# Kernel tuning notes

Hardware: AMD Instinct MI355X
Metric: run time of the kernel (lower is better)

The kernel has to match this reference:

```python
"""Hybrid bidirectional encoder trunk: 4 layers of [adaLN-modulated RMSNorm -> four parallel token mixers
(2-D neighbourhood attention, bidirectional HGRN2, chunked spatial-gating MLP, dilated sliding-window attention)
merged by per-channel sigmoid gates -> output projection] + [adaLN-modulated RMSNorm -> SwiGLU FFN], final RMSNorm.
The same parameters process two request groups:
  x_prompt (BATCH, SEQ, D_MODEL), c_prompt (BATCH, D_MODEL)        -> y_prompt (BATCH, SEQ, D_MODEL)
  x_sample (DEC_BATCH, DEC_SEQ, D_MODEL), c_sample (DEC_BATCH, D_MODEL) -> y_sample (DEC_BATCH, DEC_SEQ, D_MODEL)
"""
import jax, jax.numpy as jnp
from jax import lax
import numpy as np

D_MODEL = 1024
BATCH = 16
SEQ = 2048
DEPTH = 4
DEC_BATCH = 4
DEC_SEQ = 4096

GRID_W = 64
BRANCH_W = 256
N_BRANCH = 4
HEAD_DIM = 64
ATTN_SCALE = HEAD_DIM ** -0.5
NA_HEADS = BRANCH_W // HEAD_DIM
NA_KH = 8
NA_KW = 16
NA_QB = 16
NA_KSPAN = 32
HG_HEADS = 4
HG_DK = BRANCH_W // HG_HEADS
HG_CHUNK = 64
SG_GROUPS = 4
SG_CHUNK = 128
DIL_HEADS = BRANCH_W // HEAD_DIM
DIL_CONFIGS = ((128, 1), (512, 4), (2048, 16))
D_FF = -(-8 * D_MODEL // (3 * 256)) * 256
IN_SIZES = (3 * BRANCH_W,
            BRANCH_W, BRANCH_W, BRANCH_W, BRANCH_W, BRANCH_W,
            2 * BRANCH_W,
            3 * BRANCH_W)
IN_WIDTH = sum(IN_SIZES)
NEG = -1e30
EPS = 1e-6


def _rms_norm(x, g):
    xf = x.astype(jnp.float32)
    y = xf * lax.rsqrt(jnp.mean(xf * xf, axis=-1, keepdims=True) + EPS)
    return (y * g.astype(jnp.float32)).astype(x.dtype)


def _heads(t, n):
    return t.reshape(t.shape[0], t.shape[1], n, -1)


def _alibi_slopes(n):
    start = 2.0 ** (-8.0 / n)
    return np.array([start ** (h + 1) for h in range(n)], np.float32)


def _neighbourhood_attention(q, k, v, rpb):
    """q, k, v: (B, L, H, hd) raster order over a (ROWS, GRID_W) grid; rpb: (H, 2*NA_KH-1, 2*NA_KW-1)."""
    B, L, H, hd = q.shape
    rows = L // GRID_W
    kh = min(NA_KH, rows)
    ncb = GRID_W // NA_QB
    r = np.arange(rows)
    row_idx = np.clip(r - kh // 2, 0, rows - kh)[:, None] + np.arange(kh)[None, :]
    qcol = np.arange(GRID_W).reshape(ncb, NA_QB)
    col0 = np.clip(np.arange(ncb) * NA_QB - NA_KW // 2, 0, GRID_W - NA_KSPAN)
    col_idx = col0[:, None] + np.arange(NA_KSPAN)[None, :]
    win0 = np.clip(qcol - NA_KW // 2, 0, GRID_W - NA_KW)
    kc = col_idx[:, None, :]
    col_valid = (kc >= win0[..., None]) & (kc < win0[..., None] + NA_KW)
    row_off = row_idx - r[:, None] + NA_KH - 1
    col_off = np.clip(kc - qcol[..., None], -(NA_KW - 1), NA_KW - 1) + NA_KW - 1
    bias = rpb[:, row_off[:, None, None, :, None], col_off[None, :, :, None, :]]
    bias = jnp.where(col_valid[None, None, :, :, None, :], bias.astype(jnp.float32), NEG)
    qg = q.reshape(B, rows, ncb, NA_QB, H, hd)
    kg = k.reshape(B, rows, GRID_W, H, hd)[:, row_idx][:, :, :, col_idx]
    vg = v.reshape(B, rows, GRID_W, H, hd)[:, row_idx][:, :, :, col_idx]
    s = jnp.einsum('brnqhd,brknjhd->bhrnqkj', qg, kg, preferred_element_type=jnp.float32) * ATTN_SCALE + bias[None]
    p = jax.nn.softmax(s.reshape(B, H, rows, ncb, NA_QB, kh * NA_KSPAN), axis=-1).reshape(s.shape)
    o = jnp.einsum('bhrnqkj,brknjhd->brnqhd', p.astype(v.dtype), vg)
    return o.reshape(B, L, H, hd)


def _hgrn2_scan(q, k, logf, v):
    """Chunkwise S_t = diag(f_t) S_{t-1} + k_t v_t^T, o_t = S_t^T q_t. q, k, logf: (B, L, H, dk); v: (B, L, H, dv)."""
    B, L, H, dk = q.shape
    dv = v.shape[-1]
    C = HG_CHUNK
    nc = L // C

    def chunks(t):
        return t.reshape(B, nc, C, H, t.shape[-1]).transpose(1, 0, 3, 2, 4)

    qc, kc, gc, vc = chunks(q), chunks(k), chunks(logf), chunks(v)
    A = jnp.cumsum(gc, axis=3)
    lower = np.tril(np.ones((C, C), bool))[:, :, None]

    def step(S, inp):
        qi, ki, ai, vi = inp
        diff = ai[:, :, :, None, :] - ai[:, :, None, :, :]
        decay = jnp.where(lower, jnp.exp(jnp.where(lower, diff, 0.0)), 0.0)
        att = jnp.einsum('bhti,bhtsi,bhsi->bhts', qi, decay, ki)
        o = jnp.einsum('bhts,bhsj->bhtj', att, vi) + jnp.einsum('bhti,bhij->bhtj', qi * jnp.exp(ai), S)
        a_last = ai[:, :, -1, :]
        k_dec = ki * jnp.exp(a_last[:, :, None, :] - ai)
        S = S * jnp.exp(a_last)[..., None] + jnp.einsum('bhsi,bhsj->bhij', k_dec, vi)
        return S, o

    S0 = jnp.zeros((B, H, dk, dv), jnp.float32)
    _, o = lax.scan(step, S0, (qc, kc, A, vc))
    return o.transpose(1, 0, 3, 2, 4).reshape(B, L, H, dv)


def _hgrn2_bidirectional(f_fwd, f_bwd, q_pre, i_pre, g_pre, lb, gnorm):
    """lb: (2, HG_HEADS*HG_DK) per-direction lower bounds for this layer. Returns (B, L, BRANCH_W) float32."""
    B, L, _ = q_pre.shape
    f32 = jnp.float32
    q = jax.nn.silu(_heads(q_pre, HG_HEADS).astype(f32))
    v = _heads(i_pre, HG_HEADS).astype(f32)

    def gates(f_pre, lbd):
        x = _heads(f_pre, HG_HEADS).astype(f32)
        lbd = lbd.reshape(HG_HEADS, HG_DK)
        f = lbd + (1.0 - lbd) * jax.nn.sigmoid(x)
        kk = (1.0 - lbd) * jax.nn.sigmoid(-x)
        return kk, jnp.log(f)

    k_f, lf_f = gates(f_fwd, lb[0])
    k_b, lf_b = gates(f_bwd, lb[1])
    flip = lambda t: jnp.flip(t, axis=1)
    o = _hgrn2_scan(q, k_f, lf_f, v) + flip(_hgrn2_scan(flip(q), flip(k_b), flip(lf_b), flip(v)))
    o = o * lax.rsqrt(jnp.mean(o * o, axis=-1, keepdims=True) + EPS)
    return o.reshape(B, L, BRANCH_W) * gnorm.astype(f32) * jax.nn.silu(g_pre.astype(f32))


def _spatial_gating(uv, ln_g, ln_b, w_s, b_s):
    """uv: (B, L, 2*BRANCH_W); w_s: (SG_GROUPS, SG_CHUNK, SG_CHUNK); b_s: (SG_GROUPS, SG_CHUNK)."""
    B, L, _ = uv.shape
    z = jax.nn.gelu(uv.astype(jnp.float32))
    u, v = jnp.split(z, 2, axis=-1)
    mu = jnp.mean(v, axis=-1, keepdims=True)
    var = jnp.mean(jnp.square(v - mu), axis=-1, keepdims=True)
    v = (v - mu) * lax.rsqrt(var + EPS) * ln_g.astype(jnp.float32) + ln_b.astype(jnp.float32)
    v = v.reshape(B, L // SG_CHUNK, SG_CHUNK, SG_GROUPS, BRANCH_W // SG_GROUPS)
    mixed = jnp.einsum('gts,bnsgc->bntgc', w_s.astype(jnp.float32), v) + b_s.astype(jnp.float32).T[:, :, None]
    return u * mixed.reshape(B, L, BRANCH_W)


def _dilated_group(q, k, v, half, dil, slopes):
    """Centred dilated band: query t attends t + j*dil for |j*dil| <= half. Returns normalised out, row max, denominator."""
    B, L, H, hd = q.shape
    n = L // dil
    blk = half // dil
    nb = -(-n // blk)
    n_pad = nb * blk

    def to_classes(t):
        return t.reshape(B, n, dil, H, hd).transpose(0, 2, 3, 1, 4)

    pad_q = ((0, 0), (0, 0), (0, 0), (0, n_pad - n), (0, 0))
    pad_k = ((0, 0), (0, 0), (0, 0), (blk, n_pad - n + blk), (0, 0))
    qc = jnp.pad(to_classes(q), pad_q).reshape(B, dil, H, nb, blk, hd)

    def key_windows(t):
        tb = jnp.pad(to_classes(t), pad_k).reshape(B, dil, H, nb + 2, blk, hd)
        return jnp.concatenate([tb[:, :, :, :-2], tb[:, :, :, 1:-1], tb[:, :, :, 2:]], axis=4)

    kw, vw = key_windows(k), key_windows(v)
    qi = np.arange(n_pad).reshape(nb, blk)
    ki = (np.arange(nb)[:, None] - 1) * blk + np.arange(3 * blk)[None, :]
    step = ki[:, None, :] - qi[:, :, None]
    valid = (np.abs(step) <= blk) & (ki[:, None, :] >= 0) & (ki[:, None, :] < n)
    dist = (np.abs(step) * dil).astype(np.float32)
    bias = jnp.where(valid[None], -slopes[:, None, None, None] * dist[None], NEG)
    s = jnp.einsum('bchnqd,bchnkd->bchnqk', qc, kw, preferred_element_type=jnp.float32) * ATTN_SCALE + bias[None, None]
    m = jnp.max(s, axis=-1)
    e = jnp.exp(s - m[..., None])
    den = jnp.sum(e, axis=-1)
    o = jnp.einsum('bchnqk,bchnkd->bchnqd', e, vw.astype(jnp.float32)) / den[..., None]

    def from_classes(t):
        t = t.reshape(B, dil, H, n_pad, *t.shape[5:])[:, :, :, :n]
        t = jnp.moveaxis(t, 3, 1)
        return t.reshape(B, L, H, *t.shape[4:])

    return from_classes(o), from_classes(m), from_classes(den)


def _dilated_attention(q, k, v):
    slopes = jnp.asarray(_alibi_slopes(DIL_HEADS))
    outs, maxes, dens = [], [], []
    for window, dil in DIL_CONFIGS:
        o, m, d = _dilated_group(q, k, v, window // 2, dil, slopes)
        outs.append(o); maxes.append(m); dens.append(d)
    ms = jnp.stack(maxes)
    wts = jnp.stack(dens) * jnp.exp(ms - jnp.max(ms, axis=0))
    wts = wts / jnp.sum(wts, axis=0)
    return jnp.einsum('gblh,gblhd->blhd', wts, jnp.stack(outs))


def _token_mixer(h, w_in, w_gate, b_gate, w_branch, w_o, na_rpb, lb, hg_gnorm, sg_ln_g, sg_ln_b, sg_w, sg_b):
    B, L, _ = h.shape
    proj = h @ w_in
    cuts = [int(i) for i in np.cumsum(IN_SIZES)[:-1]]
    na_qkv, hg_ff, hg_fb, hg_q, hg_i, hg_g, sg_uv, dl_qkv = jnp.split(proj, cuts, axis=-1)
    nq, nk, nv = jnp.split(na_qkv, 3, axis=-1)
    y_na = _neighbourhood_attention(_heads(nq, NA_HEADS), _heads(nk, NA_HEADS), _heads(nv, NA_HEADS), na_rpb)
    y_hg = _hgrn2_bidirectional(hg_ff, hg_fb, hg_q, hg_i, hg_g, lb, hg_gnorm)
    y_sg = _spatial_gating(sg_uv, sg_ln_g, sg_ln_b, sg_w, sg_b)
    dq, dk, dv = jnp.split(dl_qkv, 3, axis=-1)
    y_dl = _dilated_attention(_heads(dq, DIL_HEADS), _heads(dk, DIL_HEADS), _heads(dv, DIL_HEADS))
    branches = (y_na.reshape(B, L, BRANCH_W), y_hg, y_sg, y_dl.reshape(B, L, BRANCH_W))
    merged = jnp.zeros_like(h)
    for bi in range(N_BRANCH):
        gate = jax.nn.sigmoid(h @ w_gate[bi] + b_gate[bi])
        merged = merged + gate * (branches[bi].astype(h.dtype) @ w_branch[bi])
    return merged @ w_o


def _swiglu(h, wg, wu, wd):
    return (jax.nn.silu(h @ wg) * (h @ wu)) @ wd


def _trunk(x, c, w_ada, b_ada, g_norm_mix, g_norm_ffn, w_in, w_gate, b_gate, w_branch, w_o,
           na_rpb, hg_lb, hg_gnorm, sg_ln_g, sg_ln_b, sg_w, sg_b, w_ffn_gate, w_ffn_up, w_ffn_down, g_final):
    lb_soft = jax.nn.softmax(hg_lb.astype(jnp.float32), axis=1)
    lower_bounds = jnp.cumsum(lb_soft, axis=1) - lb_soft[:, :1]
    cs = jax.nn.silu(c)
    for l in range(DEPTH):
        mod = cs @ w_ada[l] + b_ada[l]
        sh1, sc1, g1, sh2, sc2, g2 = [m[:, None, :] for m in jnp.split(mod, 6, axis=-1)]
        h = _rms_norm(x, g_norm_mix[l]) * (1 + sc1) + sh1
        y = _token_mixer(h, w_in[l], w_gate[l], b_gate[l], w_branch[l], w_o[l], na_rpb[l], lower_bounds[:, l],
                         hg_gnorm[l], sg_ln_g[l], sg_ln_b[l], sg_w[l], sg_b[l])
        x = x + (g1 * y).astype(x.dtype)
        h = _rms_norm(x, g_norm_ffn[l]) * (1 + sc2) + sh2
        x = x + (g2 * _swiglu(h, w_ffn_gate[l], w_ffn_up[l], w_ffn_down[l])).astype(x.dtype)
    return _rms_norm(x, g_final)


def setup_inputs(seed: int = 0) -> dict:
    key = jax.random.key(seed)
    ks = jax.random.split(key, 32)
    nrm = lambda i, shape, s: jax.random.normal(ks[i], shape, jnp.float32) * s
    D = D_MODEL
    return {
        "x_prompt": nrm(0, (BATCH, SEQ, D), 1.0),
        "x_sample": nrm(1, (DEC_BATCH, DEC_SEQ, D), 1.0),
        "c_prompt": nrm(2, (BATCH, D), 1.0),
        "c_sample": nrm(3, (DEC_BATCH, D), 1.0),
        "w_ada": nrm(4, (DEPTH, D, 6 * D), 0.5 * D ** -0.5),
        "b_ada": nrm(5, (DEPTH, 6 * D), 0.01),
        "g_norm_mix": 1.0 + nrm(6, (DEPTH, D), 0.1),
        "g_norm_ffn": 1.0 + nrm(7, (DEPTH, D), 0.1),
        "w_in": nrm(8, (DEPTH, D, IN_WIDTH), D ** -0.5),
        "w_gate": nrm(9, (DEPTH, N_BRANCH, D, D), D ** -0.5),
        "b_gate": nrm(10, (DEPTH, N_BRANCH, D), 0.01),
        "w_branch": nrm(11, (DEPTH, N_BRANCH, BRANCH_W, D), BRANCH_W ** -0.5),
        "w_o": nrm(12, (DEPTH, D, D), D ** -0.5),
        "na_rpb": nrm(13, (DEPTH, NA_HEADS, 2 * NA_KH - 1, 2 * NA_KW - 1), 0.2),
        "hg_lb": nrm(14, (2, DEPTH, HG_HEADS * HG_DK), 1.0),
        "hg_gnorm": 1.0 + nrm(15, (DEPTH, BRANCH_W), 0.1),
        "sg_ln_g": 1.0 + nrm(16, (DEPTH, BRANCH_W), 0.1),
        "sg_ln_b": nrm(17, (DEPTH, BRANCH_W), 0.01),
        "sg_w": nrm(18, (DEPTH, SG_GROUPS, SG_CHUNK, SG_CHUNK), SG_CHUNK ** -0.5),
        "sg_b": 1.0 + nrm(19, (DEPTH, SG_GROUPS, SG_CHUNK), 0.02),
        "w_ffn_gate": nrm(20, (DEPTH, D, D_FF), D ** -0.5),
        "w_ffn_up": nrm(21, (DEPTH, D, D_FF), D ** -0.5),
        "w_ffn_down": nrm(22, (DEPTH, D_FF, D), D_FF ** -0.5),
        "g_final": 1.0 + nrm(23, (D,), 0.1),
    }


def reference(x_prompt, x_sample, c_prompt, c_sample, w_ada, b_ada, g_norm_mix, g_norm_ffn, w_in, w_gate, b_gate,
              w_branch, w_o, na_rpb, hg_lb, hg_gnorm, sg_ln_g, sg_ln_b, sg_w, sg_b, w_ffn_gate, w_ffn_up,
              w_ffn_down, g_final):
    params = (w_ada, b_ada, g_norm_mix, g_norm_ffn, w_in, w_gate, b_gate, w_branch, w_o, na_rpb, hg_lb, hg_gnorm,
              sg_ln_g, sg_ln_b, sg_w, sg_b, w_ffn_gate, w_ffn_up, w_ffn_down, g_final)
    y_prompt = _trunk(x_prompt, c_prompt, *params)
    y_sample = _trunk(x_sample, c_sample, *params)
    return (y_prompt, y_sample)
```

## Files before the change

kernel.hip:

```cpp
#include <hip/hip_runtime.h>
#include <hip/hip_cooperative_groups.h>
#include <cstdio>
#include <cstdint>
namespace cg = cooperative_groups;

#define LAS __attribute__((address_space(3)))
typedef unsigned short bf16_t;
typedef short bf16x8 __attribute__((ext_vector_type(8)));
typedef float f32x4 __attribute__((ext_vector_type(4)));
typedef unsigned u32x4 __attribute__((ext_vector_type(4)));
typedef unsigned u32x2 __attribute__((ext_vector_type(2)));

constexpr int DM = 1024, TC = 16384, NCHUNK = 3, NIN = 3328, DFF = 2816, NLAYER = 4, NB = 20;
constexpr int P_NAQ = 0, P_NAK = 256, P_NAV = 512, P_FF = 768, P_FB = 1024, P_HQ = 1280, P_HI = 1536, P_HGATE = 1792, P_SU = 2048, P_SV = 2304, P_DQ = 2560, P_DK = 2816, P_DV = 3072;
constexpr float EPSV = 1e-6f;
constexpr int LDS_BYTES = 147456;
constexpr int NTHR = 512;

constexpr size_t OFF_CTL = 0;
constexpr size_t OFF_MOD = 16384;
constexpr size_t SZ_MOD = (size_t)NB * NLAYER * 6144 * 4;
constexpr size_t OFF_MODP = OFF_MOD + SZ_MOD;
constexpr size_t OFF_WIN = OFF_MODP + 8 * SZ_MOD;
constexpr size_t OFF_WG = OFF_WIN + (size_t)NLAYER * NIN * DM * 2;
constexpr size_t OFF_WB = OFF_WG + (size_t)NLAYER * 4 * DM * DM * 2;
constexpr size_t OFF_WO = OFF_WB + (size_t)NLAYER * DM * DM * 2;
constexpr size_t OFF_WGU = OFF_WO + (size_t)NLAYER * DM * DM * 2;
constexpr size_t OFF_WD = OFF_WGU + (size_t)NLAYER * 2 * DFF * DM * 2;
constexpr size_t OFF_SGW = OFF_WD + (size_t)NLAYER * DM * DFF * 2;
constexpr size_t OFF_H = OFF_SGW + (size_t)NLAYER * 4 * 128 * 128 * 2;
constexpr size_t OFF_P = OFF_H + (size_t)TC * DM * 2;
constexpr size_t OFF_BR = OFF_P + (size_t)TC * NIN * 2;
constexpr size_t OFF_MG = OFF_BR + (size_t)TC * DM * 2;
constexpr size_t OFF_HGST = OFF_MG + (size_t)TC * DM * 2;
constexpr size_t OFF_HGD = OFF_HGST + (size_t)256 * 8 * 4096 * 4;
constexpr size_t WS_END = OFF_HGD + (size_t)256 * 8 * 64 * 4;
constexpr size_t MERGE_SCR_PER_BLOCK = 131072 + 262144;

struct Params {
    const float* in[24];
    float* out;
    unsigned char* ws;
};

__device__ __forceinline__ unsigned pk2(float lo, float hi) { unsigned r; asm("v_cvt_pk_bf16_f32 %0, %1, %2" : "=v"(r) : "v"(lo), "v"(hi)); return r; }
__device__ __forceinline__ bf16_t f2bf(float f) { return (bf16_t)(pk2(f, 0.f) & 0xffffu); }
__device__ __forceinline__ float bf2f(unsigned b) { return __uint_as_float(b << 16); }
__device__ __forceinline__ float bflo(unsigned w) { return __uint_as_float(w << 16); }
__device__ __forceinline__ float bfhi(unsigned w) { return __uint_as_float(w & 0xffff0000u); }
__device__ __forceinline__ float sigmoidf_(float x) { return 1.f / (1.f + __expf(-x)); }
__device__ __forceinline__ float siluf_(float x) { return x * sigmoidf_(x); }
__device__ __forceinline__ float gelu_tanh(float x) { return x * sigmoidf_(1.5957691216f * (x + 0.044715f * x * x * x)); }
__device__ __forceinline__ float wave_sum(float v) {
#pragma unroll
    for (int o = 1; o < 64; o <<= 1) v += __shfl_xor(v, o);
    return v;
}
__device__ __forceinline__ int opaque_tid() { int t = threadIdx.x; asm volatile("" : "+v"(t)); return t; }
#define MFMA16(a, b, c) __builtin_amdgcn_mfma_f32_16x16x32_bf16((a), (b), (c), 0, 0, 0)

__device__ __forceinline__ int chunk_L(int ck) { return ck < 2 ? 2048 : 4096; }
__device__ __forceinline__ int chunk_bbase(int ck) { return ck * 8; }

namespace pg8 {
constexpr int BM = 256, BK = 64, HALF = 128, HTB = HALF * BK * 2, STAGE_BYTES = 8 * HTB, NXCD = 8, WGM = 8;
__host__ __device__ __forceinline__ int lds_byte(int r, int c) { const int st = (r >> 4) * 2 + (c >> 5), rr = r & 15, cc = c & 31, ob = rr * 64 + cc * 2; return st * 1024 + (ob ^ (((ob >> 9) & 1) << 5)); }
__host__ __device__ __forceinline__ void stage_rc(int b, int& R, int& C) { const int st = b / 1024, sb = b % 1024, swz = sb ^ (((sb >> 9) & 1) << 5); R = (st >> 1) * 16 + swz / 64; C = (st & 1) * 32 + (swz % 64) / 2; }
__host__ __device__ __forceinline__ int perm32(int rho) { const int n = rho >> 4, i = rho & 15; return 8 * (i >> 2) + 4 * n + (i & 3); }

struct Unit { const char* a; const char* b; int nt; int pm, pn, kind; };

struct TileOrder {
    int nM, nN, nwg, G, c;
    __device__ __forceinline__ void init(int nM_, int nN_, int G_, int c_) { nM = nM_; nN = nN_; nwg = nM * nN; G = G_; c = c_; }
    __device__ __forceinline__ bool tile(int i, int& pm, int& pn) const {
        const long L = (long)i * G + c; if (L >= nwg) return false;
        int wgid = (int)L; { const int q = nwg / NXCD, r = nwg % NXCD, xcd = wgid % NXCD, off = wgid / NXCD; wgid = (xcd < r ? xcd * (q + 1) : r * (q + 1) + (xcd - r) * q) + off; }
        const int nig = WGM * nN, gid = wgid / nig, fm = gid * WGM, gsz = (nM - fm) < WGM ? (nM - fm) : WGM;
        pm = fm + ((wgid % nig) % gsz); pn = (wgid % nig) / gsz; return true;
    }
};

template <class Epi, class Sched>
__device__ __forceinline__ void gemm_phase(LAS unsigned char* lds, const int lda, const int ldb, const Sched& S, const Epi& E) {
    const int tid = opaque_tid(), wid = __builtin_amdgcn_readfirstlane(tid >> 6), lane = tid & 63, wr = wid >> 2, wc = wid & 3, fr = lane & 15, fq = lane >> 4;
    unsigned voffA[2], voffB[2];
#pragma unroll
    for (int i = 0; i < 2; ++i) { int R, C; stage_rc(tid * 16 + i * 8192, R, C); const int Rb = Epi::PERM ? ((R & ~31) + perm32(R & 31)) : R;
        voffA[i] = (unsigned)(R * lda + C) * 2u; voffB[i] = (unsigned)(Rb * ldb + C) * 2u; }
    const size_t kstep = (size_t)(BK * 2);
    const size_t hstepA = (size_t)HALF * lda * 2, hstepB = (size_t)HALF * ldb * 2;
    const unsigned ldsw = (unsigned)wid * 1024u;
    const int aoff = lds_byte(wr * 64 + fr, fq * 8), boff = lds_byte(wc * 32 + fr, fq * 8);
#define PG8_SA(b, h) (((b) * 2 + (h)) * HTB)
#define PG8_SB(b, h) ((4 + (b) * 2 + (h)) * HTB)
#define PG8_STAGE(bufoff, gbase, voff) do { _Pragma("unroll") for (int _i = 0; _i < 2; ++_i) \
        __builtin_amdgcn_global_load_lds((const unsigned*)((const char*)(gbase) + (voff)[_i]), (LAS unsigned*)(lds + (bufoff) + ldsw + _i * 8192), 16, 0, 0); } while (0)
#define PG8_LDA(dst, b, h) do { _Pragma("unroll") for (int m = 0; m < 4; ++m) _Pragma("unroll") for (int k = 0; k < 2; ++k) dst[m][k] = *(const LAS bf16x8*)(lds + PG8_SA(b, h) + aoff + m * 2048 + k * 1024); } while (0)
#define PG8_LDB(dst, b, h) do { _Pragma("unroll") for (int n = 0; n < 2; ++n) _Pragma("unroll") for (int k = 0; k < 2; ++k) dst[n][k] = *(const LAS bf16x8*)(lds + PG8_SB(b, h) + boff + n * 2048 + k * 1024); } while (0)
#define PG8_MMA(ai, bj, At, Bt) do { __builtin_amdgcn_s_setprio(1); _Pragma("unroll") for (int m = 0; m < 4; ++m) _Pragma("unroll") for (int n = 0; n < 2; ++n) _Pragma("unroll") for (int k = 0; k < 2; ++k) \
        acc[ai][bj][m][n] = __builtin_amdgcn_mfma_f32_16x16x32_bf16(Bt[n][k], At[m][k], acc[ai][bj][m][n], 0, 0, 0); __builtin_amdgcn_s_setprio(0); } while (0)
#define PG8_WAIT_V(n) asm volatile("s_waitcnt vmcnt(" #n ")" ::: "memory")
#define PG8_WAIT_L(n) asm volatile("s_waitcnt lgkmcnt(" #n ")" ::: "memory")
#define PG8_BAR __builtin_amdgcn_s_barrier()
#define PG8_SCHED __builtin_amdgcn_sched_barrier(0)
    Unit cur, nxt; int ui = 0;
    if (!S.next(0, cur)) return;
    f32x4 acc[2][2][4][2];
#pragma unroll
    for (int a = 0; a < 2; ++a)
#pragma unroll
        for (int b = 0; b < 2; ++b)
#pragma unroll
            for (int m = 0; m < 4; ++m)
#pragma unroll
                for (int n = 0; n < 2; ++n) acc[a][b][m][n] = (f32x4){0.f, 0.f, 0.f, 0.f};
    bf16x8 At[4][2], B0[2][2], B1[2][2];
    const char* cA = cur.a; const char* cB = cur.b;
    PG8_STAGE(PG8_SB(0, 0), cB, voffB); PG8_STAGE(PG8_SA(0, 0), cA, voffA); PG8_STAGE(PG8_SB(0, 1), cB + hstepB, voffB); PG8_STAGE(PG8_SA(0, 1), cA + hstepA, voffA);
    if (wr == 1) PG8_BAR;
    PG8_WAIT_V(4); PG8_BAR;
    PG8_STAGE(PG8_SB(1, 0), cB + kstep, voffB); PG8_STAGE(PG8_SA(1, 0), cA + kstep, voffA); PG8_STAGE(PG8_SB(1, 1), cB + hstepB + kstep, voffB);
    PG8_WAIT_V(6); PG8_BAR;
    for (;;) {
        const bool has_next = S.next(ui + 1, nxt);
        const char* nA = has_next ? nxt.a : cA; const char* nB = has_next ? nxt.b : cB;
        const int nt = cur.nt;
        for (int t = 0; t < nt; t += 2) {
            const bool last = (t == nt - 2);
            const char* a1 = cA + (size_t)(t + 1) * kstep;
            const char* a2 = last ? nA : cA + (size_t)(t + 2) * kstep; const char* b2 = last ? nB : cB + (size_t)(t + 2) * kstep;
            const char* a3 = a2 + kstep; const char* b3 = b2 + kstep;
            PG8_LDB(B0, 0, 0); PG8_SCHED; PG8_LDA(At, 0, 0); PG8_STAGE(PG8_SA(1, 1), a1 + hstepA, voffA);
            PG8_WAIT_L(8); PG8_BAR; PG8_WAIT_L(0); PG8_MMA(0, 0, At, B0); PG8_BAR; PG8_SCHED;
            PG8_LDB(B1, 0, 1); PG8_STAGE(PG8_SB(0, 0), b2, voffB);
            PG8_BAR; PG8_WAIT_L(0); PG8_MMA(0, 1, At, B1); PG8_BAR;
            PG8_LDA(At, 0, 1); PG8_STAGE(PG8_SA(0, 0), a2, voffA);
            PG8_BAR; PG8_WAIT_L(0); PG8_MMA(1, 0, At, B0); PG8_BAR; PG8_SCHED;
            PG8_STAGE(PG8_SB(0, 1), b2 + hstepB, voffB);
            PG8_WAIT_V(6); PG8_BAR; PG8_MMA(1, 1, At, B1); PG8_BAR;
            PG8_LDB(B0, 1, 0); PG8_SCHED; PG8_LDA(At, 1, 0); PG8_STAGE(PG8_SA(0, 1), a2 + hstepA, voffA);
            PG8_WAIT_L(8); PG8_BAR; PG8_WAIT_L(0); PG8_MMA(0, 0, At, B0); PG8_BAR; PG8_SCHED;
            PG8_LDB(B1, 1, 1); PG8_STAGE(PG8_SB(1, 0), b3, voffB);
            PG8_BAR; PG8_WAIT_L(0); PG8_MMA(0, 1, At, B1); PG8_BAR;
            PG8_LDA(At, 1, 1); PG8_STAGE(PG8_SA(1, 0), a3, voffA);
            PG8_BAR; PG8_WAIT_L(0); PG8_MMA(1, 0, At, B0); PG8_BAR; PG8_SCHED;
            PG8_STAGE(PG8_SB(1, 1), b3 + hstepB, voffB);
            PG8_WAIT_V(6); PG8_BAR; PG8_MMA(1, 1, At, B1); PG8_BAR;
        }
        E(acc, cur, wr, wc, fr, fq);
        if (!has_next) break;
#pragma unroll
        for (int a = 0; a < 2; ++a)
#pragma unroll
            for (int b = 0; b < 2; ++b)
#pragma unroll
                for (int m = 0; m < 4; ++m)
#pragma unroll
                    for (int n = 0; n < 2; ++n) acc[a][b][m][n] = (f32x4){0.f, 0.f, 0.f, 0.f};
        cur = nxt; cA = nA; cB = nB; ++ui;
    }
    PG8_WAIT_V(0);
    if (wr == 0) PG8_BAR;
    PG8_BAR;
#undef PG8_SA
#undef PG8_SB
#undef PG8_STAGE
#undef PG8_LDA
#undef PG8_LDB
#undef PG8_MMA
#undef PG8_WAIT_V
#undef PG8_WAIT_L
#undef PG8_BAR
#undef PG8_SCHED
}
}
using pg8::Unit;

struct SchedStd {
    pg8::TileOrder to; const char* A; const char* B; size_t atile, btile; int nt;
    __device__ __forceinline__ bool next(int i, Unit& u) const {
        int pm, pn; if (!to.tile(i, pm, pn)) return false;
        u.pm = pm; u.pn = pn; u.kind = 0; u.nt = nt; u.a = A + (size_t)pm * atile; u.b = B + (size_t)pn * btile; return true;
    }
};
struct SchedMerge {
    pg8::TileOrder to; const char* H; const char* BR; const char* WG; const char* WB;
    __device__ __forceinline__ bool next(int i, Unit& u) const {
        int pm, pn; if (!to.tile(i >> 3, pm, pn)) return false;
        const int sub = i & 7, bi = sub >> 1;
        u.pm = pm; u.pn = pn; u.kind = sub;
        if (sub & 1) { u.nt = 16; u.a = H + (size_t)pm * (256 * DM * 2); u.b = WG + (size_t)bi * (DM * DM * 2) + (size_t)pn * (256 * DM * 2); }
        else { u.nt = 4; u.a = BR + (size_t)pm * (256 * DM * 2) + bi * 512; u.b = WB + (size_t)pn * (256 * DM * 2) + bi * 512; }
        return true;
    }
};

struct EpiProj {
    static constexpr bool PERM = true;
    bf16_t* O; int ldc;
    __device__ __forceinline__ void operator()(const f32x4 (&acc)[2][2][4][2], const Unit& u, int wr, int wc, int fr, int fq) const {
        const int row0 = u.pm * 256 + wr * 64 + fr, col0 = u.pn * 256 + wc * 32 + 8 * fq;
#pragma unroll
        for (int ai = 0; ai < 2; ++ai)
#pragma unroll
            for (int m = 0; m < 4; ++m) { bf16_t* rowp = O + (size_t)(row0 + ai * 128 + m * 16) * ldc + col0;
#pragma unroll
                for (int bj = 0; bj < 2; ++bj) { const f32x4 v0 = acc[ai][bj][m][0], v1 = acc[ai][bj][m][1];
                    u32x4 o; o.x = pk2(v0[0], v0[1]); o.y = pk2(v0[2], v0[3]); o.z = pk2(v1[0], v1[1]); o.w = pk2(v1[2], v1[3]);
                    *(u32x4*)(rowp + bj * 128) = o; } }
    }
};
struct EpiAct {
    static constexpr bool PERM = true;
    bf16_t* O;
    __device__ __forceinline__ void operator()(const f32x4 (&acc)[2][2][4][2], const Unit& u, int wr, int wc, int fr, int fq) const {
        const int row0 = u.pm * 256 + wr * 64 + fr, col0 = u.pn * 128 + wc * 32 + 8 * fq;
#pragma unroll
        for (int ai = 0; ai < 2; ++ai)
#pragma unroll
            for (int m = 0; m < 4; ++m) { bf16_t* rowp = O + (size_t)(row0 + ai * 128 + m * 16) * DFF + col0;
                float r[8];
#pragma unroll
                for (int n = 0; n < 2; ++n)
#pragma unroll
                    for (int j = 0; j < 4; ++j) { const float g = acc[ai][0][m][n][j], up = acc[ai][1][m][n][j]; r[n * 4 + j] = siluf_(g) * up; }
                u32x4 o; o.x = pk2(r[0], r[1]); o.y = pk2(r[2], r[3]); o.z = pk2(r[4], r[5]); o.w = pk2(r[6], r[7]);
                *(u32x4*)rowp = o; }
    }
};
struct EpiRes {
    static constexpr bool PERM = false;
    float* X; const float* gm; int L; int bbase;
    __device__ __forceinline__ void operator()(const f32x4 (&acc)[2][2][4][2], const Unit& u, int wr, int wc, int fr, int fq) const {
        const int row0 = u.pm * 256 + wr * 64 + fr, col0 = u.pn * 256 + wc * 32 + 4 * fq;
        const int b = bbase + (u.pm * 256) / L;
        const float* g = gm + (size_t)b * (NLAYER * 6144) + col0;
        f32x4 gv[2][2];
#pragma unroll
        for (int bj = 0; bj < 2; ++bj)
#pragma unroll
            for (int n = 0; n < 2; ++n) gv[bj][n] = *(const f32x4*)(g + bj * 128 + n * 16);
#pragma unroll
        for (int ai = 0; ai < 2; ++ai)
#pragma unroll
            for (int m = 0; m < 4; ++m) { float* rowp = X + (size_t)(row0 + ai * 128 + m * 16) * DM + col0;
#pragma unroll
                for (int bj = 0; bj < 2; ++bj)
#pragma unroll
                    for (int n = 0; n < 2; ++n) { f32x4* p = (f32x4*)(rowp + bj * 128 + n * 16); const f32x4 x = *p; *p = x + gv[bj][n] * acc[ai][bj][m][n]; } }
    }
};
struct EpiMerge {
    static constexpr bool PERM = true;
    bf16_t* MG; const float* bgate;
    unsigned char* scr;
    __device__ __forceinline__ void operator()(const f32x4 (&acc)[2][2][4][2], const Unit& u, int wr, int wc, int fr, int fq) const {
        const int tid = opaque_tid(), bi = u.kind >> 1;
        unsigned char* pbp = scr + tid * 16;
        unsigned char* pmp = scr + 131072 + tid * 16;
        if ((u.kind & 1) == 0) {
#pragma unroll
            for (int bj = 0; bj < 2; ++bj)
#pragma unroll
                for (int ai = 0; ai < 2; ++ai)
#pragma unroll
                    for (int m = 0; m < 4; ++m) { const f32x4 v0 = acc[ai][bj][m][0], v1 = acc[ai][bj][m][1];
                        u32x4 o; o.x = pk2(v0[0], v0[1]); o.y = pk2(v0[2], v0[3]); o.z = pk2(v1[0], v1[1]); o.w = pk2(v1[2], v1[3]);
                        *(u32x4*)pbp = o; pbp += 8192; asm volatile("" : "+v"(pbp)); }
        } else {
            const int row0 = u.pm * 256 + wr * 64 + fr, col0 = u.pn * 256 + wc * 32 + 8 * fq;
            const float* bg = bgate + bi * DM + col0;
            bf16_t* mgp = MG + (size_t)row0 * DM + col0;
#pragma unroll
            for (int bj = 0; bj < 2; ++bj) {
                const f32x4 b0 = *(const f32x4*)(bg + bj * 128), b1 = *(const f32x4*)(bg + bj * 128 + 4);
#pragma unroll
                for (int ai = 0; ai < 2; ++ai)
#pragma unroll
                    for (int m = 0; m < 4; ++m) {
                        const u32x4 pv = *(const u32x4*)pbp; pbp += 8192; asm volatile("" : "+v"(pbp));
                        const f32x4 a0 = acc[ai][bj][m][0] + b0, a1 = acc[ai][bj][m][1] + b1;
                        f32x4 r0, r1;
                        r0[0] = sigmoidf_(a0[0]) * bflo(pv.x); r0[1] = sigmoidf_(a0[1]) * bfhi(pv.x); r0[2] = sigmoidf_(a0[2]) * bflo(pv.y); r0[3] = sigmoidf_(a0[3]) * bfhi(pv.y);
                        r1[0] = sigmoidf_(a1[0]) * bflo(pv.z); r1[1] = sigmoidf_(a1[1]) * bfhi(pv.z); r1[2] = sigmoidf_(a1[2]) * bflo(pv.w); r1[3] = sigmoidf_(a1[3]) * bfhi(pv.w);
                        if (bi > 0) { r0 += *(const f32x4*)pmp; r1 += *(const f32x4*)(pmp + 8192); }
                        if (bi < 3) { *(f32x4*)pmp = r0; *(f32x4*)(pmp + 8192) = r1; }
                        else { u32x4 o; o.x = pk2(r0[0], r0[1]); o.y = pk2(r0[2], r0[3]); o.z = pk2(r1[0], r1[1]); o.w = pk2(r1[2], r1[3]);
                            bf16_t* q = mgp + (size_t)(ai * 128 + m * 16) * DM + bj * 128; asm volatile("" : "+v"(q));
                            *(u32x4*)q = o; }
                        pmp += 16384; asm volatile("" : "+v"(pmp)); }
            }
        }
    }
};

__device__ __forceinline__ void transpose_item(const float* W, int N, int k0, int n0, bf16_t* dst  , int ldwt, LAS float* scr, int lane) {
#pragma unroll 8
    for (int i = 0; i < 32; ++i) { const int kk = 2 * i + (lane >> 5); scr[kk * 33 + (lane & 31)] = W[(size_t)(k0 + kk) * N + n0 + (lane & 31)]; }
    __builtin_amdgcn_wave_barrier();
    const int c = lane & 7;
#pragma unroll
    for (int j = 0; j < 4; ++j) { const int n = (lane >> 3) + 8 * j; const LAS float* s = scr + (8 * c) * 33 + n;
        u32x4 o; o.x = pk2(s[0 * 33], s[1 * 33]); o.y = pk2(s[2 * 33], s[3 * 33]); o.z = pk2(s[4 * 33], s[5 * 33]); o.w = pk2(s[6 * 33], s[7 * 33]);
        *(u32x4*)(dst + (size_t)n * ldwt + 8 * c) = o; }
    __builtin_amdgcn_wave_barrier();
}

__device__ __forceinline__ void phase_prologue(const Params& p, LAS unsigned char* lds) {
    const int tid = opaque_tid(), lane = tid & 63, wave = tid >> 6;
    unsigned char* ws = p.ws;
    {
        LAS float* scr = (LAS float*)(lds + wave * 8704);
        const int gw = blockIdx.x * 8 + wave, NGW = gridDim.x * 8;
        constexpr int I_IN = 16 * (NIN / 32), I_G = 4 * 16 * 32, I_B = 4 * 4 * 32, I_O = 16 * 32, I_F = 16 * (DFF / 32), I_D = (DFF / 64) * 32;
        constexpr int PER_LAYER = I_IN + I_G + I_B + I_O + 2 * I_F + I_D;
        for (int it = gw; it < NLAYER * PER_LAYER; it += NGW) {
            const int l = it / PER_LAYER; int r = it % PER_LAYER;
            if (r < I_IN) { const int nb = r % (NIN / 32), kb = r / (NIN / 32);
                transpose_item(p.in[8] + (size_t)l * DM * NIN, NIN, 64 * kb, 32 * nb, (bf16_t*)(ws + OFF_WIN) + ((size_t)l * NIN + 32 * nb) * DM + 64 * kb, DM, scr, lane); continue; }
            r -= I_IN;
            if (r < I_G) { const int bi = r / 512, rr = r % 512, nb = rr % 32, kb = rr / 32;
                transpose_item(p.in[9] + ((size_t)l * 4 + bi) * DM * DM, DM, 64 * kb, 32 * nb, (bf16_t*)(ws + OFF_WG) + (((size_t)l * 4 + bi) * DM + 32 * nb) * DM + 64 * kb, DM, scr, lane); continue; }
            r -= I_G;
            if (r < I_B) { const int bi = r / 128, rr = r % 128, nb = rr % 32, kb = rr / 32;
                transpose_item(p.in[11] + ((size_t)l * 4 + bi) * 256 * DM, DM, 64 * kb, 32 * nb, (bf16_t*)(ws + OFF_WB) + ((size_t)l * DM + 32 * nb) * DM + bi * 256 + 64 * kb, DM, scr, lane); continue; }
            r -= I_B;
            if (r < I_O) { const int nb = r % 32, kb = r / 32;
                transpose_item(p.in[12] + (size_t)l * DM * DM, DM, 64 * kb, 32 * nb, (bf16_t*)(ws + OFF_WO) + ((size_t)l * DM + 32 * nb) * DM + 64 * kb, DM, scr, lane); continue; }
            r -= I_O;
            if (r < 2 * I_F) { const int which = r / I_F, rr = r % I_F, nb = rr % (DFF / 32), kb = rr / (DFF / 32);
                const int n0 = 32 * nb, row = (n0 >> 7) * 256 + (n0 & 127) + which * 128;
                transpose_item(p.in[which ? 21 : 20] + (size_t)l * DM * DFF, DFF, 64 * kb, n0, (bf16_t*)(ws + OFF_WGU) + ((size_t)l * 2 * DFF + row) * DM + 64 * kb, DM, scr, lane); continue; }
            r -= 2 * I_F;
            { const int nb = r % 32, kb = r / 32;
                transpose_item(p.in[22] + (size_t)l * DFF * DM, DM, 64 * kb, 32 * nb, (bf16_t*)(ws + OFF_WD) + ((size_t)l * DM + 32 * nb) * DFF + 64 * kb, DFF, scr, lane); }
        }
    }
    {
        const float* src = p.in[18]; bf16_t* dst = (bf16_t*)(ws + OFF_SGW);
        for (int i = blockIdx.x * NTHR + tid; i < NLAYER * 4 * 128 * 128 / 4; i += gridDim.x * NTHR) {
            const f32x4 v = *(const f32x4*)(src + 4 * (size_t)i); u32x2 o; o.x = pk2(v[0], v[1]); o.y = pk2(v[2], v[3]); *(u32x2*)(dst + 4 * (size_t)i) = o; }
    }
    __syncthreads();
    {
        LAS float* cs = (LAS float*)lds;
        float* modp = (float*)(ws + OFF_MODP);
        for (int it = blockIdx.x; it < NLAYER * 12 * 8; it += gridDim.x) {
            const int ks = it & 7, nb = (it >> 3) % 12, l = it / 96;
            __syncthreads();
            for (int e = tid; e < 128 * NB; e += NTHR) { const int kk = e / NB, b = e % NB;
                const float c = b < 16 ? p.in[2][b * DM + 128 * ks + kk] : p.in[3][(b - 16) * DM + 128 * ks + kk];
                cs[kk * NB + b] = siluf_(c); }
            __syncthreads();
            const int n = nb * 512 + tid;
            const float* w = p.in[4] + ((size_t)l * DM + 128 * ks) * 6144 + n;
            float a[NB];
#pragma unroll
            for (int b = 0; b < NB; ++b) a[b] = 0.f;
#pragma unroll 4
            for (int kk = 0; kk < 128; ++kk) { const float wv = w[(size_t)kk * 6144];
#pragma unroll
                for (int b4 = 0; b4 < NB / 4; ++b4) { const f32x4 c4 = *(const LAS f32x4*)(cs + kk * NB + 4 * b4);
                    a[4 * b4 + 0] += c4[0] * wv; a[4 * b4 + 1] += c4[1] * wv; a[4 * b4 + 2] += c4[2] * wv; a[4 * b4 + 3] += c4[3] * wv; } }
#pragma unroll
            for (int b = 0; b < NB; ++b) modp[(((size_t)ks * NB + b) * NLAYER + l) * 6144 + n] = a[b];
        }
    }
}
__device__ __forceinline__ void phase_mod_reduce(const Params& p) {
    const float* modp = (const float*)(p.ws + OFF_MODP); float* mod = (float*)(p.ws + OFF_MOD);
    constexpr int NMOD = NB * NLAYER * 6144;
    for (int i = blockIdx.x * NTHR + opaque_tid(); i < NMOD; i += gridDim.x * NTHR) {
        const int n = i % 6144, l = (i / 6144) % NLAYER;
        float s = p.in[5][l * 6144 + n];
#pragma unroll
        for (int ks = 0; ks < 8; ++ks) s += modp[(size_t)ks * NMOD + i];
        mod[i] = s;
    }
}

__device__ __forceinline__ void phase_norm_mod(const float* xsrc, float* copy_to, bf16_t* H, const float* g, const float* mod_sh, const float* mod_sc, int L, int bbase) {
    const int tid = opaque_tid(), lane = tid & 63, gw = blockIdx.x * 8 + (tid >> 6), NGW = gridDim.x * 8;
    for (int row = gw; row < TC; row += NGW) {
        const int b = bbase + row / L;
        const f32x4* xr = (const f32x4*)(xsrc + (size_t)row * DM) + lane;
        f32x4 v[4]; float s = 0.f;
#pragma unroll
        for (int j = 0; j < 4; ++j) { v[j] = xr[64 * j]; s += (v[j][0] * v[j][0] + v[j][1] * v[j][1]) + (v[j][2] * v[j][2] + v[j][3] * v[j][3]); }
        const float rstd = rsqrtf(wave_sum(s) * (1.f / DM) + EPSV);
        if (copy_to) { f32x4* cr = (f32x4*)(copy_to + (size_t)row * DM) + lane;
#pragma unroll
            for (int j = 0; j < 4; ++j) cr[64 * j] = v[j]; }
        const f32x4* gr = (const f32x4*)g + lane;
        const f32x4* shr = (const f32x4*)(mod_sh + (size_t)b * (NLAYER * 6144)) + lane;
        const f32x4* scr = (const f32x4*)(mod_sc + (size_t)b * (NLAYER * 6144)) + lane;
        u32x2* o = (u32x2*)(H + (size_t)row * DM) + lane;
#pragma unroll
        for (int j = 0; j < 4; ++j) { const f32x4 gg = gr[64 * j], sh = shr[64 * j], sc = scr[64 * j];
            const f32x4 y = v[j] * rstd * gg * (sc + 1.f) + sh;
            u32x2 w; w.x = pk2(y[0], y[1]); w.y = pk2(y[2], y[3]); o[64 * j] = w; }
    }
}
__device__ __forceinline__ void phase_final_norm(float* X, const float* g) {
    const int tid = opaque_tid(), lane = tid & 63, gw = blockIdx.x * 8 + (tid >> 6), NGW = gridDim.x * 8;
    for (int row = gw; row < TC; row += NGW) {
        f32x4* xr = (f32x4*)(X + (size_t)row * DM) + lane;
        f32x4 v[4]; float s = 0.f;
#pragma unroll
        for (int j = 0; j < 4; ++j) { v[j] = xr[64 * j]; s += (v[j][0] * v[j][0] + v[j][1] * v[j][1]) + (v[j][2] * v[j][2] + v[j][3] * v[j][3]); }
        const float rstd = rsqrtf(wave_sum(s) * (1.f / DM) + EPSV);
        const f32x4* gr = (const f32x4*)g + lane;
#pragma unroll
        for (int j = 0; j < 4; ++j) xr[64 * j] = v[j] * rstd * gr[64 * j];
    }
}

struct AttnState { f32x4 o[4]; float m, l; };
constexpr int VT_LD = 40;
constexpr int VT_BYTES = 64 * VT_LD * 2;
struct KVRegs { bf16x8 k[2][2]; u32x4 v[4]; };
template <class TokK, class TokV>
__device__ __forceinline__ void kv_load(KVRegs& kv, const bf16_t* P, int kcol, int vcol, int lane, int fq, const TokK& tok_k, const TokV& tok_v) {
#pragma unroll
    for (int t = 0; t < 2; ++t) { const bf16_t* kp = P + (size_t)tok_k(t) * NIN + kcol + 8 * fq; kv.k[t][0] = *(const bf16x8*)kp; kv.k[t][1] = *(const bf16x8*)(kp + 32); }
#pragma unroll
    for (int i = 0; i < 4; ++i) { const int pc = lane + 64 * i, key = pc >> 3, ch = pc & 7; kv.v[i] = *(const u32x4*)(P + (size_t)tok_v(key) * NIN + vcol + 8 * ch); }
}
__device__ __forceinline__ void attn_stage_v(LAS bf16_t* vt, const KVRegs& kv, int lane) {
#pragma unroll
    for (int i = 0; i < 4; ++i) { const int pc = lane + 64 * i, key = pc >> 3, ch = pc & 7;
        const u32x4 v = kv.v[i];
        const int slot = 8 * ((key & 15) >> 2) + 4 * (key >> 4) + (key & 3);
        LAS bf16_t* d = vt + ch * VT_LD + slot;
        d[0 * 8 * VT_LD] = (bf16_t)(v.x & 0xffffu); d[1 * 8 * VT_LD] = (bf16_t)(v.x >> 16);
        d[2 * 8 * VT_LD] = (bf16_t)(v.y & 0xffffu); d[3 * 8 * VT_LD] = (bf16_t)(v.y >> 16);
        d[4 * 8 * VT_LD] = (bf16_t)(v.z & 0xffffu); d[5 * 8 * VT_LD] = (bf16_t)(v.z >> 16);
        d[6 * 8 * VT_LD] = (bf16_t)(v.w & 0xffffu); d[7 * 8 * VT_LD] = (bf16_t)(v.w >> 16); }
}
__device__ __forceinline__ void attn_update(AttnState& st, const float (&s)[2][4], const bool (&valid)[2][4], LAS bf16_t* vt, int fr, int fq) {
    float mx = fmaxf(fmaxf(fmaxf(s[0][0], s[0][1]), fmaxf(s[0][2], s[0][3])), fmaxf(fmaxf(s[1][0], s[1][1]), fmaxf(s[1][2], s[1][3])));
    mx = fmaxf(mx, __shfl_xor(mx, 16)); mx = fmaxf(mx, __shfl_xor(mx, 32));
    const float mn = fmaxf(st.m, mx), alpha = __expf(st.m - mn);
    float pv[2][4]; float ps = 0.f;
#pragma unroll
    for (int t = 0; t < 2; ++t)
#pragma unroll
        for (int r = 0; r < 4; ++r) { pv[t][r] = valid[t][r] ? __expf(s[t][r] - mn) : 0.f; ps += pv[t][r]; }
    st.m = mn; st.l = st.l * alpha + ps;
    union { bf16x8 v; unsigned u[4]; } pf;
    pf.u[0] = pk2(pv[0][0], pv[0][1]); pf.u[1] = pk2(pv[0][2], pv[0][3]); pf.u[2] = pk2(pv[1][0], pv[1][1]); pf.u[3] = pk2(pv[1][2], pv[1][3]);
    __builtin_amdgcn_wave_barrier();
#pragma unroll
    for (int dt = 0; dt < 4; ++dt) {
        const bf16x8 vf = *(const LAS bf16x8*)(vt + ((fr & 7) * 8 + 2 * dt + (fr >> 3)) * VT_LD + 8 * fq);
        st.o[dt] = st.o[dt] * alpha;
        st.o[dt] = MFMA16(vf, pf.v, st.o[dt]);
    }
    __builtin_amdgcn_wave_barrier();
}

__device__ __forceinline__ void na_item(int item, const bf16_t* P, bf16_t* BR, const float* rpb  , int L, LAS unsigned char* lds) {
    const int tid = opaque_tid(), lane = tid & 63, wave = tid >> 6, fr = lane & 15, fq = lane >> 4;
    const int rr = item >> 1, h = (item & 1) * 2 + (wave >> 2), n = wave & 3;
    const int rows = L >> 6, seq = rr / rows, r = rr % rows, seqbase = seq * L;
    const int r0 = min(max(r - 4, 0), rows - 8);
    LAS bf16_t* vt = (LAS bf16_t*)(lds + wave * VT_BYTES);
    const int qtok = seqbase + r * 64 + 16 * n + fr;
    bf16x8 qf[2];
#pragma unroll
    for (int ks = 0; ks < 2; ++ks) qf[ks] = *(const bf16x8*)(P + (size_t)qtok * NIN + P_NAQ + 64 * h + 32 * ks + 8 * fq);
    const int col0 = min(max(16 * n - 8, 0), 32), qcol = 16 * n + fr, win0 = min(max(qcol - 8, 0), 48);
    AttnState st;
#pragma unroll
    for (int dt = 0; dt < 4; ++dt) st.o[dt] = (f32x4){0.f, 0.f, 0.f, 0.f};
    st.m = -1e30f; st.l = 0.f;
    const float* rp = rpb + h * (15 * 31);
    KVRegs cur;
    { const int rowtok = seqbase + r0 * 64 + col0; kv_load(cur, P, P_NAK + 64 * h, P_NAV + 64 * h, lane, fq, [&](int t) { return rowtok + 16 * t + fr; }, [&](int key) { return rowtok + key; }); }
#pragma unroll 2
    for (int kr = 0; kr < 8; ++kr) {
        const int krow = r0 + kr;
        KVRegs nxt;
        { const int rowtok = seqbase + min(krow + 1, r0 + 7) * 64 + col0;
          kv_load(nxt, P, P_NAK + 64 * h, P_NAV + 64 * h, lane, fq, [&](int t) { return rowtok + 16 * t + fr; }, [&](int key) { return rowtok + key; }); }
        const float* rrow = rp + (krow - r + 7) * 31;
        float bias[2][4]; bool valid[2][4];
#pragma unroll
        for (int t = 0; t < 2; ++t)
#pragma unroll
            for (int g = 0; g < 4; ++g) { const int kc = col0 + 16 * t + 4 * fq + g; valid[t][g] = (kc >= win0) && (kc < win0 + 16);
                bias[t][g] = rrow[min(max(kc - qcol + 15, 0), 30)]; }
        attn_stage_v(vt, cur, lane);
        f32x4 sacc[2];
#pragma unroll
        for (int t = 0; t < 2; ++t) { sacc[t] = (f32x4){0.f, 0.f, 0.f, 0.f};
#pragma unroll
            for (int ks = 0; ks < 2; ++ks) sacc[t] = MFMA16(cur.k[t][ks], qf[ks], sacc[t]); }
        float s[2][4];
#pragma unroll
        for (int t = 0; t < 2; ++t)
#pragma unroll
            for (int g = 0; g < 4; ++g) s[t][g] = valid[t][g] ? sacc[t][g] * 0.125f + bias[t][g] : -1e30f;
        attn_update(st, s, valid, vt, fr, fq);
        cur = nxt;
    }
    float l = st.l; l += __shfl_xor(l, 16); l += __shfl_xor(l, 32);
    const float inv = 1.f / l;
    bf16_t* orow = BR + (size_t)qtok * DM + 0 + 64 * h + 4 * fq;
#pragma unroll
    for (int dt = 0; dt < 4; ++dt) { u32x2 o; o.x = pk2(st.o[dt][0] * inv, st.o[dt][1] * inv); o.y = pk2(st.o[dt][2] * inv, st.o[dt][3] * inv); *(u32x2*)(orow + 16 * dt) = o; }
}

constexpr int DL_OLD = 68;
constexpr int DL_O_OFF = 8 * VT_BYTES;
constexpr int DL_M_OFF = DL_O_OFF + 256 * DL_OLD * 4;
constexpr int DL_L_OFF = DL_M_OFF + 1024;
__device__ __forceinline__ void dl_item(int item, const bf16_t* P, bf16_t* BR, int L, LAS unsigned char* lds) {
    const int tid = opaque_tid(), lane = tid & 63, wave = tid >> 6, fr = lane & 15, fq = lane >> 4;
    const int sp = item >> 2, h = item & 3;
    const int t0 = sp * 256, seq = t0 / L, seqbase = seq * L, p0 = t0 - seqbase;
    LAS bf16_t* vt = (LAS bf16_t*)(lds + wave * VT_BYTES);
    LAS float* OL = (LAS float*)(lds + DL_O_OFF); LAS float* ML = (LAS float*)(lds + DL_M_OFF); LAS float* LL = (LAS float*)(lds + DL_L_OFF);
    __syncthreads();
    for (int e = tid; e < 256 * DL_OLD; e += NTHR) OL[e] = 0.f;
    if (tid < 256) { ML[tid] = -1e30f; LL[tid] = 0.f; }
    __syncthreads();
    const float slope = (h == 0) ? 0.25f : (h == 1) ? 0.0625f : (h == 2) ? 0.015625f : 0.00390625f;
    for (int cfg = 0; cfg < 3; ++cfg) {
        const int dsh = 2 * cfg, dil = 1 << dsh, n = L >> dsh;
        for (int qi = 0; qi < 2; ++qi) {
            const int qt = 2 * wave + qi;
            const int r = (cfg == 0) ? 0 : (cfg == 1) ? (qt >> 2) : qt;
            const int sub = (cfg == 0) ? qt : (cfg == 1) ? (qt & 3) : 0;
            const int j0 = (p0 >> dsh) + 16 * sub, qj = j0 + fr;
            const int qtok = seqbase + (qj << dsh) + r;
            bf16x8 qf[2];
#pragma unroll
            for (int ks = 0; ks < 2; ++ks) qf[ks] = *(const bf16x8*)(P + (size_t)qtok * NIN + P_DQ + 64 * h + 32 * ks + 8 * fq);
            AttnState st;
#pragma unroll
            for (int dt = 0; dt < 4; ++dt) st.o[dt] = (f32x4){0.f, 0.f, 0.f, 0.f};
            st.m = -1e30f; st.l = 0.f;
            int s_lo = 0, s_hi = 5;
            while (s_lo < 5 && j0 - 64 + 32 * s_lo + 32 <= 0) ++s_lo;
            while (s_hi > s_lo && j0 - 64 + 32 * (s_hi - 1) >= n) --s_hi;
            KVRegs cur;
            { const int kb = j0 - 64 + 32 * s_lo;
              kv_load(cur, P, P_DK + 64 * h, P_DV + 64 * h, lane, fq, [&](int t) { const int kj = min(max(kb + 16 * t + fr, 0), n - 1); return seqbase + (kj << dsh) + r; },
                      [&](int key) { const int kj = min(max(kb + key, 0), n - 1); return seqbase + (kj << dsh) + r; }); }
            for (int sx = s_lo; sx < s_hi; ++sx) {
                const int kb = j0 - 64 + 32 * sx;
                KVRegs nxt;
                { const int kb2 = j0 - 64 + 32 * min(sx + 1, s_hi - 1);
                  kv_load(nxt, P, P_DK + 64 * h, P_DV + 64 * h, lane, fq, [&](int t) { const int kj = min(max(kb2 + 16 * t + fr, 0), n - 1); return seqbase + (kj << dsh) + r; },
                          [&](int key) { const int kj = min(max(kb2 + key, 0), n - 1); return seqbase + (kj << dsh) + r; }); }
                attn_stage_v(vt, cur, lane);
                f32x4 sacc[2];
#pragma unroll
                for (int t = 0; t < 2; ++t) { sacc[t] = (f32x4){0.f, 0.f, 0.f, 0.f};
#pragma unroll
                    for (int ks = 0; ks < 2; ++ks) sacc[t] = MFMA16(cur.k[t][ks], qf[ks], sacc[t]); }
                float s[2][4]; bool valid[2][4];
#pragma unroll
                for (int t = 0; t < 2; ++t)
#pragma unroll
                    for (int g = 0; g < 4; ++g) { const int kj = kb + 16 * t + 4 * fq + g; const int dist = abs(kj - qj);
                        const bool v = (dist <= 64) && (kj >= 0) && (kj < n);
                        valid[t][g] = v; s[t][g] = v ? sacc[t][g] * 0.125f - slope * (float)(dist << dsh) : -1e30f; }
                attn_update(st, s, valid, vt, fr, fq);
                cur = nxt;
            }
            float l = st.l; l += __shfl_xor(l, 16); l += __shfl_xor(l, 32);
            const int ql = ((16 * sub + fr) << dsh) + r;
            const float mo = ML[ql], lo = LL[ql], mn = fmaxf(mo, st.m), a = __expf(mo - mn), b = __expf(st.m - mn);
            LAS float* orow = OL + ql * DL_OLD + 4 * fq;
#pragma unroll
            for (int dt = 0; dt < 4; ++dt) { f32x4 ov = *(LAS f32x4*)(orow + 16 * dt); ov = ov * a + st.o[dt] * b; *(LAS f32x4*)(orow + 16 * dt) = ov; }
            __builtin_amdgcn_wave_barrier();
            if (fq == 0) { ML[ql] = mn; LL[ql] = lo * a + l * b; }
        }
        __syncthreads();
    }
    for (int e = tid; e < 256 * 8; e += NTHR) { const int ql = e >> 3, c8 = e & 7;
        const float inv = 1.f / LL[ql]; const LAS float* orow = OL + ql * DL_OLD + 8 * c8;
        const f32x4 a = *(const LAS f32x4*)orow, b = *(const LAS f32x4*)(orow + 4);
        u32x4 o; o.x = pk2(a[0] * inv, a[1] * inv); o.y = pk2(a[2] * inv, a[3] * inv); o.z = pk2(b[0] * inv, b[1] * inv); o.w = pk2(b[2] * inv, b[3] * inv);
        *(u32x4*)(BR + (size_t)(t0 + ql) * DM + 768 + 64 * h + 8 * c8) = o; }
}

constexpr int SG_WLD = 136, SG_VLD = 136;
constexpr int SG_V_OFF = 128 * SG_WLD * 2;
__device__ __forceinline__ void sg_item(int item, const bf16_t* P, bf16_t* BR, const bf16_t* sgw  , const float* ln_g, const float* ln_b, const float* sgb  , LAS unsigned char* lds) {
    const int tid = opaque_tid(), lane = tid & 63, wave = tid >> 6, fr = lane & 15, fq = lane >> 4;
    const int nc = item >> 2, g = item & 3, t0 = nc * 128;
    LAS bf16_t* WL = (LAS bf16_t*)lds; LAS bf16_t* VT = (LAS bf16_t*)(lds + SG_V_OFF);
    __syncthreads();
    for (int e = tid; e < 128 * 16; e += NTHR) { const int row = e >> 4, c8 = e & 15;
        *(LAS u32x4*)(WL + row * SG_WLD + 8 * c8) = *(const u32x4*)(sgw + ((size_t)g * 128 + row) * 128 + 8 * c8); }
    {
        const int s = tid >> 2, qd = tid & 3;
        const bf16_t* vp = P + (size_t)(t0 + s) * NIN + P_SV + 64 * qd;
        float sum = 0.f, sq = 0.f;
#pragma unroll
        for (int i = 0; i < 8; ++i) { const u32x4 w = *(const u32x4*)(vp + 8 * i);
            const unsigned ww[4] = {w.x, w.y, w.z, w.w};
#pragma unroll
            for (int j = 0; j < 4; ++j) { const float a = gelu_tanh(bflo(ww[j])), b = gelu_tanh(bfhi(ww[j])); sum += a + b; sq += a * a + b * b; } }
        sum += __shfl_xor(sum, 1); sum += __shfl_xor(sum, 2); sq += __shfl_xor(sq, 1); sq += __shfl_xor(sq, 2);
        const float mean = sum * (1.f / 256.f), var = fmaxf(sq * (1.f / 256.f) - mean * mean, 0.f), rstd = rsqrtf(var + EPSV);
        const bf16_t* gp = P + (size_t)(t0 + s) * NIN + P_SV + 64 * g + 16 * qd;
#pragma unroll
        for (int i = 0; i < 2; ++i) { const u32x4 w = *(const u32x4*)(gp + 8 * i);
            const unsigned ww[4] = {w.x, w.y, w.z, w.w};
#pragma unroll
            for (int j = 0; j < 4; ++j) {
                const int c = 16 * qd + 8 * i + 2 * j, ch = 64 * g + c;
                const float a = (gelu_tanh(bflo(ww[j])) - mean) * rstd * ln_g[ch] + ln_b[ch], b = (gelu_tanh(bfhi(ww[j])) - mean) * rstd * ln_g[ch + 1] + ln_b[ch + 1];
                VT[c * SG_VLD + s] = f2bf(a); VT[(c + 1) * SG_VLD + s] = f2bf(b); } }
    }
    __syncthreads();
    f32x4 acc[4];
#pragma unroll
    for (int ni = 0; ni < 4; ++ni) acc[ni] = (f32x4){0.f, 0.f, 0.f, 0.f};
#pragma unroll
    for (int ks = 0; ks < 4; ++ks) { const bf16x8 a = *(const LAS bf16x8*)(WL + (16 * wave + fr) * SG_WLD + 32 * ks + 8 * fq);
#pragma unroll
        for (int ni = 0; ni < 4; ++ni) { const bf16x8 b = *(const LAS bf16x8*)(VT + (16 * ni + fr) * SG_VLD + 32 * ks + 8 * fq); acc[ni] = MFMA16(a, b, acc[ni]); } }
#pragma unroll
    for (int reg = 0; reg < 4; ++reg) { const int t = 16 * wave + 4 * fq + reg; const float bs = sgb[g * 128 + t];
        const bf16_t* up = P + (size_t)(t0 + t) * NIN + P_SU + 64 * g; bf16_t* op = BR + (size_t)(t0 + t) * DM + 512 + 64 * g;
#pragma unroll
        for (int ni = 0; ni < 4; ++ni) { const int c = 16 * ni + fr; const float u = gelu_tanh(bf2f(up[c])); op[c] = f2bf(u * (acc[ni][reg] + bs)); } }
}

constexpr int HG_LF_OFF = 0;
constexpr int HG_T_OFF = 32768;
constexpr int HG_TLD = 72, HG_TB = 64 * HG_TLD * 2;
__device__ __forceinline__ float hg_lb(const float* hg_lb_in, int dir, int l, int ch) {
    const float* q = hg_lb_in + (size_t)dir * NLAYER * 256 + ch;
    const float a0 = q[0], a1 = q[256], a2 = q[512], a3 = q[768];
    const float mx = fmaxf(fmaxf(a0, a1), fmaxf(a2, a3));
    const float e0 = __expf(a0 - mx), e1 = __expf(a1 - mx), e2 = __expf(a2 - mx), e3 = __expf(a3 - mx);
    const float num = (l >= 1 ? e1 : 0.f) + (l >= 2 ? e2 : 0.f) + (l >= 3 ? e3 : 0.f);
    return num / (e0 + e1 + e2 + e3);
}
constexpr int HG_TOT_OFF = HG_T_OFF + 10 * HG_TB;
constexpr int HG_LB_OFF = HG_TOT_OFF + 2048;
__device__ __forceinline__ void hg_front(const bf16_t* P, int t0, int h, int l, const float* hg_lb_in, LAS unsigned char* lds) {
    const int tid = opaque_tid();
    LAS float* LF = (LAS float*)(lds + HG_LF_OFF); LAS float* TOT = (LAS float*)(lds + HG_TOT_OFF); LAS float* LBS = (LAS float*)(lds + HG_LB_OFF);
    if (tid < 128) LBS[tid] = hg_lb(hg_lb_in, tid >> 6, l, 64 * h + (tid & 63));
    __syncthreads();
    {
        const int s = tid >> 3, i0 = 8 * (tid & 7);
#pragma unroll
        for (int dir = 0; dir < 2; ++dir) {
            const u32x4 w = *(const u32x4*)(P + (size_t)(t0 + s) * NIN + (dir ? P_FB : P_FF) + 64 * h + i0);
            const unsigned ww[4] = {w.x, w.y, w.z, w.w};
#pragma unroll
            for (int j = 0; j < 4; ++j) {
                const float lb0 = LBS[dir * 64 + i0 + 2 * j], lb1 = LBS[dir * 64 + i0 + 2 * j + 1];
                const float f0 = lb0 + (1.f - lb0) * sigmoidf_(bflo(ww[j])), f1 = lb1 + (1.f - lb1) * sigmoidf_(bfhi(ww[j]));
                LF[dir * 4096 + s * 64 + i0 + 2 * j] = __logf(f0); LF[dir * 4096 + s * 64 + i0 + 2 * j + 1] = __logf(f1); }
        }
    }
    __syncthreads();
    {
        const int dir = tid >> 8, seg = (tid >> 6) & 3, i = tid & 63;
        LAS float* a = LF + dir * 4096 + i;
        float r[16]; float run = 0.f;
#pragma unroll
        for (int k = 0; k < 16; ++k) { const int sidx = dir ? (16 * seg + 15 - k) : (16 * seg + k); run += a[sidx * 64]; r[k] = run; }
        TOT[(dir * 4 + seg) * 64 + i] = run;
        __syncthreads();
        float off = 0.f;
#pragma unroll
        for (int q = 0; q < 4; ++q) { const float tq = TOT[(dir * 4 + q) * 64 + i]; off += (dir ? (q > seg) : (q < seg)) ? tq : 0.f; }
#pragma unroll
        for (int k = 0; k < 16; ++k) { const int sidx = dir ? (16 * seg + 15 - k) : (16 * seg + k); a[sidx * 64] = r[k] + off; }
    }
    __syncthreads();
}
__device__ __forceinline__ float hg_kk(LAS unsigned char* lds, int dir, int i, float x) { const float lb = ((LAS float*)(lds + HG_LB_OFF))[dir * 64 + i]; return (1.f - lb) * sigmoidf_(-x); }

__device__ __forceinline__ void hgA_item(int item, const bf16_t* P, float* HGST, float* HGD, int l, const float* hg_lb_in, LAS unsigned char* lds) {
    const int tid = opaque_tid(), lane = tid & 63, wave = tid >> 6, fr = lane & 15, fq = lane >> 4;
    const int cc = item >> 2, h = item & 3, t0 = cc * 64;
    __syncthreads();
    hg_front(P, t0, h, l, hg_lb_in, lds);
    LAS float* LF = (LAS float*)(lds + HG_LF_OFF);
    LAS bf16_t* KD0 = (LAS bf16_t*)(lds + HG_T_OFF); LAS bf16_t* KD1 = (LAS bf16_t*)(lds + HG_T_OFF + HG_TB); LAS bf16_t* VT = (LAS bf16_t*)(lds + HG_T_OFF + 2 * HG_TB);
    {
        const int s = tid >> 3, i0 = 8 * (tid & 7);
#pragma unroll
        for (int dir = 0; dir < 2; ++dir) {
            const u32x4 w = *(const u32x4*)(P + (size_t)(t0 + s) * NIN + (dir ? P_FB : P_FF) + 64 * h + i0);
            const unsigned ww[4] = {w.x, w.y, w.z, w.w};
            LAS bf16_t* KD = dir ? KD1 : KD0; const LAS float* A = LF + dir * 4096; const int slast = dir ? 0 : 63;
#pragma unroll
            for (int j = 0; j < 8; ++j) { const int i = i0 + j; const float x = (j & 1) ? bfhi(ww[j >> 1]) : bflo(ww[j >> 1]);
                const float kd = hg_kk(lds, dir, i, x) * __expf(A[slast * 64 + i] - A[s * 64 + i]);
                KD[i * HG_TLD + s] = f2bf(kd); }
        }
        const u32x4 w = *(const u32x4*)(P + (size_t)(t0 + s) * NIN + P_HI + 64 * h + i0);
        const unsigned ww[4] = {w.x, w.y, w.z, w.w};
#pragma unroll
        for (int j = 0; j < 8; ++j) VT[(i0 + j) * HG_TLD + s] = (bf16_t)((j & 1) ? (ww[j >> 1] >> 16) : (ww[j >> 1] & 0xffffu));
        if (tid < 128) { const int dir = tid >> 6, i = tid & 63; HGD[((size_t)(cc * 4 + h) * 2 + dir) * 64 + i] = __expf(LF[dir * 4096 + (dir ? 0 : 63) * 64 + i]); }
    }
    __syncthreads();
    {
        const int dir = wave >> 2, mt = wave & 3; const LAS bf16_t* KD = dir ? KD1 : KD0;
        f32x4 acc[4];
#pragma unroll
        for (int ni = 0; ni < 4; ++ni) acc[ni] = (f32x4){0.f, 0.f, 0.f, 0.f};
#pragma unroll
        for (int ks = 0; ks < 2; ++ks) { const bf16x8 a = *(const LAS bf16x8*)(VT + (16 * mt + fr) * HG_TLD + 32 * ks + 8 * fq);
#pragma unroll
            for (int ni = 0; ni < 4; ++ni) { const bf16x8 b = *(const LAS bf16x8*)(KD + (16 * ni + fr) * HG_TLD + 32 * ks + 8 * fq); acc[ni] = MFMA16(a, b, acc[ni]); } }
        float* dst = HGST + ((size_t)(cc * 4 + h) * 2 + dir) * 4096;
#pragma unroll
        for (int ni = 0; ni < 4; ++ni)
#pragma unroll
            for (int reg = 0; reg < 4; ++reg) dst[(16 * mt + 4 * fq + reg) * 64 + 16 * ni + fr] = acc[ni][reg];
    }
}
__device__ __forceinline__ void hgB_phase(float* HGST, const float* HGD, int L) {
    const int ncs = L >> 6, nseq = TC / L, total = nseq * 8 * 4096;
    for (int e = blockIdx.x * NTHR + opaque_tid(); e < total; e += gridDim.x * NTHR) {
        const int ji = e & 4095, dir = (e >> 12) & 1, h = (e >> 13) & 3, seq = e >> 15, i = ji & 63;
        float S = 0.f;
        for (int c0 = 0; c0 < ncs; c0 += 8) {
            float u[8], d[8];
#pragma unroll
            for (int k = 0; k < 8; ++k) { const int cc = seq * ncs + (dir ? (ncs - 1 - (c0 + k)) : (c0 + k)); const size_t o = ((size_t)(cc * 4 + h) * 2 + dir);
                u[k] = HGST[o * 4096 + ji]; d[k] = HGD[o * 64 + i]; }
#pragma unroll
            for (int k = 0; k < 8; ++k) { const int cc = seq * ncs + (dir ? (ncs - 1 - (c0 + k)) : (c0 + k)); const size_t o = ((size_t)(cc * 4 + h) * 2 + dir);
                HGST[o * 4096 + ji] = S; S = S * d[k] + u[k]; }
        }
    }
}
__device__ __forceinline__ void hgC_item(int item, const bf16_t* P, bf16_t* BR, const float* HGST, int l, const float* hg_lb_in, const float* gnorm  , LAS unsigned char* lds) {
    const int tid = opaque_tid(), lane = tid & 63, wave = tid >> 6, fr = lane & 15, fq = lane >> 4;
    const int cc = item >> 2, h = item & 3, t0 = cc * 64;
    __syncthreads();
    hg_front(P, t0, h, l, hg_lb_in, lds);
    LAS float* LF = (LAS float*)(lds + HG_LF_OFF);
#define HGT(k) ((LAS bf16_t*)(lds + HG_T_OFF + (k) * HG_TB))
    {
        const int s = tid >> 3, i0 = 8 * (tid & 7);
        const u32x4 wq = *(const u32x4*)(P + (size_t)(t0 + s) * NIN + P_HQ + 64 * h + i0);
        const unsigned wqq[4] = {wq.x, wq.y, wq.z, wq.w};
#pragma unroll
        for (int dir = 0; dir < 2; ++dir) {
            const u32x4 w = *(const u32x4*)(P + (size_t)(t0 + s) * NIN + (dir ? P_FB : P_FF) + 64 * h + i0);
            const unsigned ww[4] = {w.x, w.y, w.z, w.w};
            const LAS float* A = LF + dir * 4096;
            u32x4 oq, ok, oe; unsigned* oqp = (unsigned*)&oq; unsigned* okp = (unsigned*)&ok; unsigned* oep = (unsigned*)&oe;
#pragma unroll
            for (int j2 = 0; j2 < 4; ++j2) { float qt[2], kt[2], qe[2];
#pragma unroll
                for (int e = 0; e < 2; ++e) { const int i = i0 + 2 * j2 + e; const float x = e ? bfhi(ww[j2]) : bflo(ww[j2]); const float qs = siluf_(e ? bfhi(wqq[j2]) : bflo(wqq[j2]));
                    const float a = A[s * 64 + i], ref = A[32 * 64 + i];
                    const float d1 = fminf(fmaxf(a - ref, -80.f), 80.f);
                    qt[e] = qs * __expf(d1); kt[e] = hg_kk(lds, dir, i, x) * __expf(-d1); qe[e] = qs * __expf(a); }
                oqp[j2] = pk2(qt[0], qt[1]); okp[j2] = pk2(kt[0], kt[1]); oep[j2] = pk2(qe[0], qe[1]); }
            *(LAS u32x4*)(HGT(0 + dir) + s * HG_TLD + i0) = oq; *(LAS u32x4*)(HGT(2 + dir) + s * HG_TLD + i0) = ok; *(LAS u32x4*)(HGT(4 + dir) + s * HG_TLD + i0) = oe;
        }
        const u32x4 w = *(const u32x4*)(P + (size_t)(t0 + s) * NIN + P_HI + 64 * h + i0);
        const unsigned ww[4] = {w.x, w.y, w.z, w.w};
        LAS bf16_t* VT = HGT(6);
#pragma unroll
        for (int j = 0; j < 8; ++j) VT[(i0 + j) * HG_TLD + s] = (bf16_t)((j & 1) ? (ww[j >> 1] >> 16) : (ww[j >> 1] & 0xffffu));
        { const int dir = tid >> 8, j = (tid >> 2) & 63, i4 = 16 * (tid & 3);
          const float* src = HGST + ((size_t)(cc * 4 + h) * 2 + dir) * 4096 + j * 64 + i4; LAS bf16_t* dstp = HGT(8 + dir) + j * HG_TLD + i4;
#pragma unroll
          for (int q = 0; q < 2; ++q) { const f32x4 a = *(const f32x4*)(src + 8 * q), b = *(const f32x4*)(src + 8 * q + 4);
              u32x4 o; o.x = pk2(a[0], a[1]); o.y = pk2(a[2], a[3]); o.z = pk2(b[0], b[1]); o.w = pk2(b[2], b[3]); *(LAS u32x4*)(dstp + 8 * q) = o; } }
    }
    __syncthreads();
    {
        const int mt = wave >> 1;
#pragma unroll
        for (int q = 0; q < 2; ++q) { const int nt = 2 * (wave & 1) + q;
            f32x4 af = (f32x4){0.f, 0.f, 0.f, 0.f}, ab = (f32x4){0.f, 0.f, 0.f, 0.f};
            if (nt <= mt) {
#pragma unroll
                for (int ks = 0; ks < 2; ++ks) af = MFMA16(*(const LAS bf16x8*)(HGT(0) + (16 * mt + fr) * HG_TLD + 32 * ks + 8 * fq), *(const LAS bf16x8*)(HGT(2) + (16 * nt + fr) * HG_TLD + 32 * ks + 8 * fq), af); }
            if (nt >= mt) {
#pragma unroll
                for (int ks = 0; ks < 2; ++ks) ab = MFMA16(*(const LAS bf16x8*)(HGT(1) + (16 * mt + fr) * HG_TLD + 32 * ks + 8 * fq), *(const LAS bf16x8*)(HGT(3) + (16 * nt + fr) * HG_TLD + 32 * ks + 8 * fq), ab); }
            const int s = 16 * nt + fr;
#pragma unroll
            for (int reg = 0; reg < 4; ++reg) { const int t = 16 * mt + 4 * fq + reg;
                const float v = ((s <= t) ? af[reg] : 0.f) + ((s >= t) ? ab[reg] : 0.f);
                HGT(7)[t * HG_TLD + s] = f2bf(v); } }
    }
    __syncthreads();
    if (wave < 4) {
        const int mt = wave;
        f32x4 acc[4];
#pragma unroll
        for (int ni = 0; ni < 4; ++ni) acc[ni] = (f32x4){0.f, 0.f, 0.f, 0.f};
#pragma unroll
        for (int pr = 0; pr < 3; ++pr) { const LAS bf16_t* Am = (pr == 0) ? HGT(7) : (pr == 1) ? HGT(4) : HGT(5); const LAS bf16_t* Bm = (pr == 0) ? HGT(6) : (pr == 1) ? HGT(8) : HGT(9);
#pragma unroll
            for (int ks = 0; ks < 2; ++ks) { const bf16x8 a = *(const LAS bf16x8*)(Am + (16 * mt + fr) * HG_TLD + 32 * ks + 8 * fq);
#pragma unroll
                for (int ni = 0; ni < 4; ++ni) acc[ni] = MFMA16(a, *(const LAS bf16x8*)(Bm + (16 * ni + fr) * HG_TLD + 32 * ks + 8 * fq), acc[ni]); } }
#pragma unroll
        for (int reg = 0; reg < 4; ++reg) { const int t = 16 * mt + 4 * fq + reg;
            float ss = acc[0][reg] * acc[0][reg] + acc[1][reg] * acc[1][reg] + acc[2][reg] * acc[2][reg] + acc[3][reg] * acc[3][reg];
            ss += __shfl_xor(ss, 1); ss += __shfl_xor(ss, 2); ss += __shfl_xor(ss, 4); ss += __shfl_xor(ss, 8);
            const float rn = rsqrtf(ss * (1.f / 64.f) + EPSV);
            const bf16_t* gp = P + (size_t)(t0 + t) * NIN + P_HGATE + 64 * h; bf16_t* op = BR + (size_t)(t0 + t) * DM + 256 + 64 * h;
#pragma unroll
            for (int ni = 0; ni < 4; ++ni) { const int j = 16 * ni + fr; op[j] = f2bf(acc[ni][reg] * rn * gnorm[64 * h + j] * siluf_(bf2f(gp[j]))); } }
    }
#undef HGT
}

#define XB_TMO      128
#define XB_XCNT(j)  (256  + 64 * (j))
#define XB_XSUB(j)  (1280 + 64 * (j))
#define XB_XGEN(j)  (2304 + 64 * (j))
#define XB_TOP      3328
#define XB_TOPGEN   3392
#define XCD_BAR_WORDS 3456
#define XB_SPIN_CAP (1u << 22)
__device__ __forceinline__ unsigned xb_ld(unsigned* p)              { return __hip_atomic_load(p, __ATOMIC_RELAXED, __HIP_MEMORY_SCOPE_AGENT); }
__device__ __forceinline__ unsigned xb_add(unsigned* p, unsigned v) { return __hip_atomic_fetch_add(p, v, __ATOMIC_RELAXED, __HIP_MEMORY_SCOPE_AGENT); }
__device__ __forceinline__ unsigned xb_xcc_id() { return (unsigned)__builtin_amdgcn_s_getreg((3 << 11) | 20) & 0xFu; }
#define XB_SPIN(cond, bar) do { unsigned _sp = 0; while (cond) { __builtin_amdgcn_s_sleep(1); \
    if ((++_sp & 255u) == 0u) { if (xb_ld(&(bar)[XB_TMO])) break; if (_sp > XB_SPIN_CAP) { atomicAdd(&(bar)[XB_TMO], 1u); break; } } } } while (0)
struct XcdBarrier { unsigned* bar; unsigned x; volatile LAS unsigned* st; };
__device__ __forceinline__ XcdBarrier xcd_barrier_post(unsigned* bar, volatile LAS unsigned* st) {
    XcdBarrier b; b.bar = bar; b.x = xb_xcc_id(); b.st = st;
    if (threadIdx.x == 0) (void)xb_add(&bar[XB_XCNT(b.x)], 1u);
    return b;
}
__device__ __forceinline__ void xcd_barrier_complete(unsigned* bar, unsigned x, unsigned& nloc, unsigned& nx) {
    const unsigned G = gridDim.x * gridDim.y * gridDim.z;
    unsigned sum, cnt, mine, sp = 0u;
    for (;;) {
        sum = 0u; cnt = 0u; mine = 0u;
#pragma unroll
        for (unsigned j = 0; j < 16; ++j) { const unsigned c = xb_ld(&bar[XB_XCNT(j)]); sum += c; cnt += (c > 0u) ? 1u : 0u; mine = (j == x) ? c : mine; }
        if (sum == G) break;
        __builtin_amdgcn_s_sleep(1);
        if ((++sp & 255u) == 0u) { if (xb_ld(&bar[XB_TMO])) break; if (sp > XB_SPIN_CAP) { atomicAdd(&bar[XB_TMO], 1u); break; } }
    }
    nloc = mine > 0u ? mine : 1u; nx = cnt > 0u ? cnt : 1u;
}
__device__ __forceinline__ void xcd_barrier(const XcdBarrier& b) {
    asm volatile("s_waitcnt vmcnt(0)" ::: "memory");
    __syncthreads();
    if (threadIdx.x == 0) {
        unsigned* bar = b.bar;
        __builtin_amdgcn_s_waitcnt(0);
        unsigned nloc = b.st[0], nx = b.st[1];
        if (nloc == 0u) { xcd_barrier_complete(bar, b.x, nloc, nx); b.st[0] = nloc; b.st[1] = nx; }
        const unsigned old = xb_add(&bar[XB_XSUB(b.x)], 1u);
        const unsigned gen = old / nloc;
        if (old + 1u == (gen + 1u) * nloc) {
            __builtin_amdgcn_fence(__ATOMIC_RELEASE, "agent");
            asm volatile("s_waitcnt vmcnt(0)" ::: "memory");
            const unsigned og = xb_add(&bar[XB_TOP], 1u);
            const unsigned tg = og / nx;
            if (og + 1u == (tg + 1u) * nx) xb_add(&bar[XB_TOPGEN], 1u);
            else XB_SPIN(xb_ld(&bar[XB_TOPGEN]) == tg, bar);
            __builtin_amdgcn_fence(__ATOMIC_ACQUIRE, "agent");
            xb_add(&bar[XB_XGEN(b.x)], 1u);
            asm volatile("s_waitcnt vmcnt(0)" ::: "memory");
        } else {
            XB_SPIN(xb_ld(&bar[XB_XGEN(b.x)]) == gen, bar);
            __builtin_amdgcn_fence(__ATOMIC_ACQUIRE, "agent");
            asm volatile("s_waitcnt vmcnt(0)" ::: "memory");
        }
    }
    __syncthreads();
}

#define GRID_SYNC() xcd_barrier(xbar)
#ifndef MIXREP
#define MIXREP 1
#endif

__global__ void __launch_bounds__(512, 2) fwd_megakernel(Params p) {
    extern __shared__ __attribute__((aligned(16))) unsigned char smem[];
    LAS unsigned char* lds = (LAS unsigned char*)smem;
    cg::grid_group grid = cg::this_grid();
    unsigned char* ws = p.ws;
    const int G = gridDim.x, c = blockIdx.x;
    float* MOD = (float*)(ws + OFF_MOD);
    bf16_t* H = (bf16_t*)(ws + OFF_H); bf16_t* P = (bf16_t*)(ws + OFF_P); bf16_t* BR = (bf16_t*)(ws + OFF_BR); bf16_t* MG = (bf16_t*)(ws + OFF_MG);
    bf16_t* ACT = P;
    float* HGST = (float*)(ws + OFF_HGST); float* HGD = (float*)(ws + OFF_HGD);

    volatile LAS unsigned* xst = (volatile LAS unsigned*)(lds + LDS_BYTES - 16);
    if (threadIdx.x == 0) { xst[0] = 0u; xst[1] = 0u; }
    __syncthreads();
    const XcdBarrier xbar = xcd_barrier_post((unsigned*)(ws + OFF_CTL), xst);
#ifndef SKIP_PRO
    phase_prologue(p, lds);
#endif
    grid.sync();
    phase_mod_reduce(p);
    GRID_SYNC();

    for (int ck = 0; ck < NCHUNK; ++ck) {
        const int L = chunk_L(ck), bbase = chunk_bbase(ck);
        float* X = p.out + (size_t)ck * TC * DM;
        const float* xin = (ck < 2) ? p.in[0] + (size_t)ck * TC * DM : p.in[1];
        for (int l = 0; l < NLAYER; ++l) {
            const float* modl = MOD + (size_t)l * 6144;
            phase_norm_mod(l == 0 ? xin : X, l == 0 ? X : nullptr, H, p.in[6] + l * DM, modl + 0, modl + 1024, L, bbase);
            GRID_SYNC();
#ifndef SKIP_G1
            { SchedStd S; S.to.init(TC / 256, NIN / 256, G, c); S.A = (const char*)H; S.B = (const char*)(ws + OFF_WIN) + (size_t)l * NIN * DM * 2; S.atile = 256 * DM * 2; S.btile = 256 * DM * 2; S.nt = DM / 64;
              EpiProj E; E.O = P; E.ldc = NIN;
              pg8::gemm_phase(lds, DM, DM, S, E); }
            #endif
            GRID_SYNC();
            for (int rep = 0; rep < MIXREP; ++rep) {
#ifndef SKIP_MIX1
            for (int it = c; it < 256 + 1024; it += G) {
                if (it < 256) dl_item(it, P, BR, L, lds);
                else hgA_item(it - 256, P, HGST, HGD, l, p.in[14], lds);
            }
            #endif
            GRID_SYNC();
#ifndef SKIP_MIX2
            hgB_phase(HGST, HGD, L);
            for (int it = c; it < 512 + 512; it += G) {
                if (it < 512) { __syncthreads(); na_item(it, P, BR, p.in[13] + (size_t)l * 4 * 15 * 31, L, lds); }
                else sg_item(it - 512, P, BR, (const bf16_t*)(ws + OFF_SGW) + (size_t)l * 4 * 128 * 128, p.in[16] + l * 256, p.in[17] + l * 256, p.in[19] + l * 512, lds);
            }
            #endif
            GRID_SYNC();
#ifndef SKIP_MIX3
            for (int it = c; it < 1024; it += G) hgC_item(it, P, BR, HGST, l, p.in[14], p.in[15] + l * 256, lds);
            #endif
            GRID_SYNC();
            }
#ifndef SKIP_MERGE
            { SchedMerge S; S.to.init(TC / 256, DM / 256, G, c); S.H = (const char*)H; S.BR = (const char*)BR; S.WG = (const char*)(ws + OFF_WG) + (size_t)l * 4 * DM * DM * 2; S.WB = (const char*)(ws + OFF_WB) + (size_t)l * DM * DM * 2;
              EpiMerge E; E.MG = MG; E.bgate = p.in[10] + (size_t)l * 4 * DM; E.scr = (unsigned char*)P + (size_t)c * MERGE_SCR_PER_BLOCK;
              pg8::gemm_phase(lds, DM, DM, S, E); }
            #endif
            GRID_SYNC();
#ifndef SKIP_WO
            { SchedStd S; S.to.init(TC / 256, DM / 256, G, c); S.A = (const char*)MG; S.B = (const char*)(ws + OFF_WO) + (size_t)l * DM * DM * 2; S.atile = 256 * DM * 2; S.btile = 256 * DM * 2; S.nt = DM / 64;
              EpiRes E; E.X = X; E.gm = modl + 2048; E.L = L; E.bbase = bbase;
              pg8::gemm_phase(lds, DM, DM, S, E); }
            #endif
            GRID_SYNC();
            phase_norm_mod(X, nullptr, H, p.in[7] + l * DM, modl + 3072, modl + 4096, L, bbase);
            GRID_SYNC();
#ifndef SKIP_F1
            { SchedStd S; S.to.init(TC / 256, 2 * DFF / 256, G, c); S.A = (const char*)H; S.B = (const char*)(ws + OFF_WGU) + (size_t)l * 2 * DFF * DM * 2; S.atile = 256 * DM * 2; S.btile = 256 * DM * 2; S.nt = DM / 64;
              EpiAct E; E.O = ACT;
              pg8::gemm_phase(lds, DM, DM, S, E); }
            #endif
            GRID_SYNC();
#ifndef SKIP_F2
            { SchedStd S; S.to.init(TC / 256, DM / 256, G, c); S.A = (const char*)ACT; S.B = (const char*)(ws + OFF_WD) + (size_t)l * DM * DFF * 2; S.atile = (size_t)256 * DFF * 2; S.btile = (size_t)256 * DFF * 2; S.nt = DFF / 64;
              EpiRes E; E.X = X; E.gm = modl + 5120; E.L = L; E.bbase = bbase;
              pg8::gemm_phase(lds, DFF, DFF, S, E); }
            #endif
            GRID_SYNC();
        }
        phase_final_norm(X, p.in[23]);
    }
}

extern "C" void kernel_launch(void* const* d_in, const int* in_sizes, int n_in, void* d_out, int out_size, void* d_ws, size_t ws_size, hipStream_t stream) {
    static int grid = 0;
    if (grid == 0) {
        if (n_in != 24 || ws_size < WS_END) { fprintf(stderr, "kernel_launch: unexpected n_in %d or ws_size %zu (need %zu)\n", n_in, ws_size, (size_t)WS_END); grid = -1; return; }
        int dev = 0, cus = 0, per_cu = 0;
        hipGetDevice(&dev);
        hipDeviceGetAttribute(&cus, hipDeviceAttributeMultiprocessorCount, dev);
        if (hipFuncSetAttribute((const void*)fwd_megakernel, hipFuncAttributeMaxDynamicSharedMemorySize, LDS_BYTES) != hipSuccess) { fprintf(stderr, "kernel_launch: hipFuncSetAttribute failed\n"); grid = -1; return; }
        hipOccupancyMaxActiveBlocksPerMultiprocessor(&per_cu, (const void*)fwd_megakernel, NTHR, LDS_BYTES);
        if (per_cu < 1) { fprintf(stderr, "kernel_launch: occupancy query says %d blocks per CU\n", per_cu); per_cu = 1; }
        (void)hipGetLastError();
        grid = cus;
        if (grid > 272) grid = 272;
    }
    if (grid < 0) return;
    if (hipMemsetAsync((char*)d_ws + OFF_CTL, 0, 16384, stream) != hipSuccess) { fprintf(stderr, "kernel_launch: memset of control words failed\n"); return; }
    Params p{};
    for (int i = 0; i < 24; ++i) p.in[i] = (const float*)d_in[i];
    p.out = (float*)d_out; p.ws = (unsigned char*)d_ws;
    void* args[] = {&p};
    hipError_t e = hipLaunchCooperativeKernel((const void*)fwd_megakernel, dim3(grid), dim3(NTHR), args, LDS_BYTES, stream);
    if (e != hipSuccess) fprintf(stderr, "cooperative launch failed: %s (grid %d)\n", hipGetErrorString(e), grid);
}
```

Measured before the change: 12.41 ms.

## Rebalance mixer phases: two heads per wave, defer HGRN gate GEMM into NA phase

Neighbourhood and dilated attention now process two heads (or two query tiles) per wave with interleaved QK, softmax and PV, using doubled LDS V staging. This halves the NA item count and gives the scheduler more independent MFMA work. With a 256-block grid, the HGRN gate column tile is dropped from the input-projection GEMM and recomputed by a quarter of the blocks during the NA/SG phase, with SG items spread over the rest. Dilated attention items are remapped for locality, and the HGRN lb table is hoisted per phase. The cost is higher LDS and register pressure and a schedule tuned for a specific grid size.

```diff
diff --git a/kernel.hip b/kernel.hip
--- a/kernel.hip
+++ b/kernel.hip
@@ -14,7 +14,7 @@
 constexpr int DM = 1024, TC = 16384, NCHUNK = 3, NIN = 3328, DFF = 2816, NLAYER = 4, NB = 20;
 constexpr int P_NAQ = 0, P_NAK = 256, P_NAV = 512, P_FF = 768, P_FB = 1024, P_HQ = 1280, P_HI = 1536, P_HGATE = 1792, P_SU = 2048, P_SV = 2304, P_DQ = 2560, P_DK = 2816, P_DV = 3072;
 constexpr float EPSV = 1e-6f;
-constexpr int LDS_BYTES = 147456;
+constexpr int LDS_BYTES = 163840;
 constexpr int NTHR = 512;
 
 constexpr size_t OFF_CTL = 0;
@@ -178,11 +178,16 @@
 using pg8::Unit;
 
 struct SchedStd {
-    pg8::TileOrder to; const char* A; const char* B; size_t atile, btile; int nt;
+    pg8::TileOrder to; const char* A; const char* B; size_t atile, btile; int nt; int skip_pn;
     __device__ __forceinline__ bool next(int i, Unit& u) const {
         int pm, pn; if (!to.tile(i, pm, pn)) return false;
+        pn += (pn >= skip_pn) ? 1 : 0;
         u.pm = pm; u.pn = pn; u.kind = 0; u.nt = nt; u.a = A + (size_t)pm * atile; u.b = B + (size_t)pn * btile; return true;
     }
+};
+struct SchedOne {
+    const char* A; const char* B; int nt, pm, pn;
+    __device__ __forceinline__ bool next(int i, Unit& u) const { if (i > 0) return false; u.pm = pm; u.pn = pn; u.kind = 0; u.nt = nt; u.a = A; u.b = B; return true; }
 };
 struct SchedMerge {
     pg8::TileOrder to; const char* H; const char* BR; const char* WG; const char* WB;
@@ -438,10 +443,10 @@
         d[4 * 8 * VT_LD] = (bf16_t)(v.z & 0xffffu); d[5 * 8 * VT_LD] = (bf16_t)(v.z >> 16);
         d[6 * 8 * VT_LD] = (bf16_t)(v.w & 0xffffu); d[7 * 8 * VT_LD] = (bf16_t)(v.w >> 16); }
 }
-__device__ __forceinline__ void attn_update(AttnState& st, const float (&s)[2][4], const bool (&valid)[2][4], LAS bf16_t* vt, int fr, int fq) {
+__device__ __forceinline__ void attn_softmax(AttnState& st, const float (&s)[2][4], const bool (&valid)[2][4], bf16x8& pfo, float& alpha) {
     float mx = fmaxf(fmaxf(fmaxf(s[0][0], s[0][1]), fmaxf(s[0][2], s[0][3])), fmaxf(fmaxf(s[1][0], s[1][1]), fmaxf(s[1][2], s[1][3])));
     mx = fmaxf(mx, __shfl_xor(mx, 16)); mx = fmaxf(mx, __shfl_xor(mx, 32));
-    const float mn = fmaxf(st.m, mx), alpha = __expf(st.m - mn);
+    const float mn = fmaxf(st.m, mx); alpha = __expf(st.m - mn);
     float pv[2][4]; float ps = 0.f;
 #pragma unroll
     for (int t = 0; t < 2; ++t)
@@ -450,135 +455,161 @@
     st.m = mn; st.l = st.l * alpha + ps;
     union { bf16x8 v; unsigned u[4]; } pf;
     pf.u[0] = pk2(pv[0][0], pv[0][1]); pf.u[1] = pk2(pv[0][2], pv[0][3]); pf.u[2] = pk2(pv[1][0], pv[1][1]); pf.u[3] = pk2(pv[1][2], pv[1][3]);
-    __builtin_amdgcn_wave_barrier();
+    pfo = pf.v;
+}
+__device__ __forceinline__ void attn_pv(AttnState& st, const bf16x8 pf, const float alpha, const LAS bf16_t* vt, int fr, int fq) {
 #pragma unroll
     for (int dt = 0; dt < 4; ++dt) {
         const bf16x8 vf = *(const LAS bf16x8*)(vt + ((fr & 7) * 8 + 2 * dt + (fr >> 3)) * VT_LD + 8 * fq);
         st.o[dt] = st.o[dt] * alpha;
-        st.o[dt] = MFMA16(vf, pf.v, st.o[dt]);
-    }
-    __builtin_amdgcn_wave_barrier();
+        st.o[dt] = MFMA16(vf, pf, st.o[dt]);
+    }
+}
+__device__ __forceinline__ void attn_qk(f32x4 (&sacc)[2], const KVRegs& kv, const bf16x8 (&qf)[2]) {
+#pragma unroll
+    for (int t = 0; t < 2; ++t) { sacc[t] = (f32x4){0.f, 0.f, 0.f, 0.f};
+#pragma unroll
+        for (int ks = 0; ks < 2; ++ks) sacc[t] = MFMA16(kv.k[t][ks], qf[ks], sacc[t]); }
 }
 
 __device__ __forceinline__ void na_item(int item, const bf16_t* P, bf16_t* BR, const float* rpb  , int L, LAS unsigned char* lds) {
     const int tid = opaque_tid(), lane = tid & 63, wave = tid >> 6, fr = lane & 15, fq = lane >> 4;
-    const int rr = item >> 1, h = (item & 1) * 2 + (wave >> 2), n = wave & 3;
+    const int rr = item, n = wave & 3, h0 = 2 * (wave >> 2);
     const int rows = L >> 6, seq = rr / rows, r = rr % rows, seqbase = seq * L;
     const int r0 = min(max(r - 4, 0), rows - 8);
-    LAS bf16_t* vt = (LAS bf16_t*)(lds + wave * VT_BYTES);
+    LAS bf16_t* vt[2] = {(LAS bf16_t*)(lds + (2 * wave) * VT_BYTES), (LAS bf16_t*)(lds + (2 * wave + 1) * VT_BYTES)};
     const int qtok = seqbase + r * 64 + 16 * n + fr;
-    bf16x8 qf[2];
-#pragma unroll
-    for (int ks = 0; ks < 2; ++ks) qf[ks] = *(const bf16x8*)(P + (size_t)qtok * NIN + P_NAQ + 64 * h + 32 * ks + 8 * fq);
     const int col0 = min(max(16 * n - 8, 0), 32), qcol = 16 * n + fr, win0 = min(max(qcol - 8, 0), 48);
-    AttnState st;
-#pragma unroll
-    for (int dt = 0; dt < 4; ++dt) st.o[dt] = (f32x4){0.f, 0.f, 0.f, 0.f};
-    st.m = -1e30f; st.l = 0.f;
-    const float* rp = rpb + h * (15 * 31);
-    KVRegs cur;
-    { const int rowtok = seqbase + r0 * 64 + col0; kv_load(cur, P, P_NAK + 64 * h, P_NAV + 64 * h, lane, fq, [&](int t) { return rowtok + 16 * t + fr; }, [&](int key) { return rowtok + key; }); }
-#pragma unroll 2
+    bf16x8 qf[2][2]; AttnState st[2]; KVRegs cur[2];
+#pragma unroll
+    for (int c = 0; c < 2; ++c) {
+#pragma unroll
+        for (int ks = 0; ks < 2; ++ks) qf[c][ks] = *(const bf16x8*)(P + (size_t)qtok * NIN + P_NAQ + 64 * (h0 + c) + 32 * ks + 8 * fq);
+#pragma unroll
+        for (int dt = 0; dt < 4; ++dt) st[c].o[dt] = (f32x4){0.f, 0.f, 0.f, 0.f};
+        st[c].m = -1e30f; st[c].l = 0.f;
+        const int rowtok = seqbase + r0 * 64 + col0;
+        kv_load(cur[c], P, P_NAK + 64 * (h0 + c), P_NAV + 64 * (h0 + c), lane, fq, [&](int t) { return rowtok + 16 * t + fr; }, [&](int key) { return rowtok + key; });
+    }
     for (int kr = 0; kr < 8; ++kr) {
         const int krow = r0 + kr;
-        KVRegs nxt;
+        KVRegs nxt[2];
         { const int rowtok = seqbase + min(krow + 1, r0 + 7) * 64 + col0;
-          kv_load(nxt, P, P_NAK + 64 * h, P_NAV + 64 * h, lane, fq, [&](int t) { return rowtok + 16 * t + fr; }, [&](int key) { return rowtok + key; }); }
-        const float* rrow = rp + (krow - r + 7) * 31;
-        float bias[2][4]; bool valid[2][4];
+#pragma unroll
+          for (int c = 0; c < 2; ++c) kv_load(nxt[c], P, P_NAK + 64 * (h0 + c), P_NAV + 64 * (h0 + c), lane, fq, [&](int t) { return rowtok + 16 * t + fr; }, [&](int key) { return rowtok + key; }); }
+        float bias[2][2][4]; bool valid[2][4];
 #pragma unroll
         for (int t = 0; t < 2; ++t)
 #pragma unroll
             for (int g = 0; g < 4; ++g) { const int kc = col0 + 16 * t + 4 * fq + g; valid[t][g] = (kc >= win0) && (kc < win0 + 16);
-                bias[t][g] = rrow[min(max(kc - qcol + 15, 0), 30)]; }
-        attn_stage_v(vt, cur, lane);
-        f32x4 sacc[2];
-#pragma unroll
-        for (int t = 0; t < 2; ++t) { sacc[t] = (f32x4){0.f, 0.f, 0.f, 0.f};
-#pragma unroll
-            for (int ks = 0; ks < 2; ++ks) sacc[t] = MFMA16(cur.k[t][ks], qf[ks], sacc[t]); }
-        float s[2][4];
-#pragma unroll
-        for (int t = 0; t < 2; ++t)
-#pragma unroll
-            for (int g = 0; g < 4; ++g) s[t][g] = valid[t][g] ? sacc[t][g] * 0.125f + bias[t][g] : -1e30f;
-        attn_update(st, s, valid, vt, fr, fq);
-        cur = nxt;
-    }
-    float l = st.l; l += __shfl_xor(l, 16); l += __shfl_xor(l, 32);
-    const float inv = 1.f / l;
-    bf16_t* orow = BR + (size_t)qtok * DM + 0 + 64 * h + 4 * fq;
-#pragma unroll
-    for (int dt = 0; dt < 4; ++dt) { u32x2 o; o.x = pk2(st.o[dt][0] * inv, st.o[dt][1] * inv); o.y = pk2(st.o[dt][2] * inv, st.o[dt][3] * inv); *(u32x2*)(orow + 16 * dt) = o; }
+                const int bi = (h0 * 15 + (krow - r + 7)) * 31 + min(max(kc - qcol + 15, 0), 30);
+                bias[0][t][g] = rpb[bi]; bias[1][t][g] = rpb[bi + 15 * 31]; }
+        attn_stage_v(vt[0], cur[0], lane); attn_stage_v(vt[1], cur[1], lane);
+        __builtin_amdgcn_wave_barrier();
+        bf16x8 pf[2]; float alpha[2];
+#pragma unroll
+        for (int c = 0; c < 2; ++c) {
+            f32x4 sacc[2]; attn_qk(sacc, cur[c], qf[c]);
+            float sc[2][4];
+#pragma unroll
+            for (int t = 0; t < 2; ++t)
+#pragma unroll
+                for (int g = 0; g < 4; ++g) sc[t][g] = valid[t][g] ? sacc[t][g] * 0.125f + bias[c][t][g] : -1e30f;
+            attn_softmax(st[c], sc, valid, pf[c], alpha[c]);
+        }
+#pragma unroll
+        for (int c = 0; c < 2; ++c) attn_pv(st[c], pf[c], alpha[c], vt[c], fr, fq);
+        __builtin_amdgcn_wave_barrier();
+        cur[0] = nxt[0]; cur[1] = nxt[1];
+    }
+#pragma unroll
+    for (int c = 0; c < 2; ++c) {
+        float l = st[c].l; l += __shfl_xor(l, 16); l += __shfl_xor(l, 32);
+        const float inv = 1.f / l;
+        bf16_t* orow = BR + (size_t)qtok * DM + 0 + 64 * (h0 + c) + 4 * fq;
+#pragma unroll
+        for (int dt = 0; dt < 4; ++dt) { u32x2 o; o.x = pk2(st[c].o[dt][0] * inv, st[c].o[dt][1] * inv); o.y = pk2(st[c].o[dt][2] * inv, st[c].o[dt][3] * inv); *(u32x2*)(orow + 16 * dt) = o; }
+    }
 }
 
 constexpr int DL_OLD = 68;
-constexpr int DL_O_OFF = 8 * VT_BYTES;
+constexpr int DL_O_OFF = 16 * VT_BYTES;
 constexpr int DL_M_OFF = DL_O_OFF + 256 * DL_OLD * 4;
 constexpr int DL_L_OFF = DL_M_OFF + 1024;
 __device__ __forceinline__ void dl_item(int item, const bf16_t* P, bf16_t* BR, int L, LAS unsigned char* lds) {
     const int tid = opaque_tid(), lane = tid & 63, wave = tid >> 6, fr = lane & 15, fq = lane >> 4;
     const int sp = item >> 2, h = item & 3;
     const int t0 = sp * 256, seq = t0 / L, seqbase = seq * L, p0 = t0 - seqbase;
-    LAS bf16_t* vt = (LAS bf16_t*)(lds + wave * VT_BYTES);
+    LAS bf16_t* vt[2] = {(LAS bf16_t*)(lds + (2 * wave) * VT_BYTES), (LAS bf16_t*)(lds + (2 * wave + 1) * VT_BYTES)};
     LAS float* OL = (LAS float*)(lds + DL_O_OFF); LAS float* ML = (LAS float*)(lds + DL_M_OFF); LAS float* LL = (LAS float*)(lds + DL_L_OFF);
     __syncthreads();
     for (int e = tid; e < 256 * DL_OLD; e += NTHR) OL[e] = 0.f;
     if (tid < 256) { ML[tid] = -1e30f; LL[tid] = 0.f; }
     __syncthreads();
     const float slope = (h == 0) ? 0.25f : (h == 1) ? 0.0625f : (h == 2) ? 0.015625f : 0.00390625f;
+    const int kcol = P_DK + 64 * h, vcol = P_DV + 64 * h;
     for (int cfg = 0; cfg < 3; ++cfg) {
-        const int dsh = 2 * cfg, dil = 1 << dsh, n = L >> dsh;
-        for (int qi = 0; qi < 2; ++qi) {
-            const int qt = 2 * wave + qi;
-            const int r = (cfg == 0) ? 0 : (cfg == 1) ? (qt >> 2) : qt;
-            const int sub = (cfg == 0) ? qt : (cfg == 1) ? (qt & 3) : 0;
-            const int j0 = (p0 >> dsh) + 16 * sub, qj = j0 + fr;
-            const int qtok = seqbase + (qj << dsh) + r;
-            bf16x8 qf[2];
-#pragma unroll
-            for (int ks = 0; ks < 2; ++ks) qf[ks] = *(const bf16x8*)(P + (size_t)qtok * NIN + P_DQ + 64 * h + 32 * ks + 8 * fq);
-            AttnState st;
-#pragma unroll
-            for (int dt = 0; dt < 4; ++dt) st.o[dt] = (f32x4){0.f, 0.f, 0.f, 0.f};
-            st.m = -1e30f; st.l = 0.f;
-            int s_lo = 0, s_hi = 5;
-            while (s_lo < 5 && j0 - 64 + 32 * s_lo + 32 <= 0) ++s_lo;
-            while (s_hi > s_lo && j0 - 64 + 32 * (s_hi - 1) >= n) --s_hi;
-            KVRegs cur;
-            { const int kb = j0 - 64 + 32 * s_lo;
-              kv_load(cur, P, P_DK + 64 * h, P_DV + 64 * h, lane, fq, [&](int t) { const int kj = min(max(kb + 16 * t + fr, 0), n - 1); return seqbase + (kj << dsh) + r; },
-                      [&](int key) { const int kj = min(max(kb + key, 0), n - 1); return seqbase + (kj << dsh) + r; }); }
-            for (int sx = s_lo; sx < s_hi; ++sx) {
-                const int kb = j0 - 64 + 32 * sx;
-                KVRegs nxt;
-                { const int kb2 = j0 - 64 + 32 * min(sx + 1, s_hi - 1);
-                  kv_load(nxt, P, P_DK + 64 * h, P_DV + 64 * h, lane, fq, [&](int t) { const int kj = min(max(kb2 + 16 * t + fr, 0), n - 1); return seqbase + (kj << dsh) + r; },
-                          [&](int key) { const int kj = min(max(kb2 + key, 0), n - 1); return seqbase + (kj << dsh) + r; }); }
-                attn_stage_v(vt, cur, lane);
-                f32x4 sacc[2];
-#pragma unroll
-                for (int t = 0; t < 2; ++t) { sacc[t] = (f32x4){0.f, 0.f, 0.f, 0.f};
-#pragma unroll
-                    for (int ks = 0; ks < 2; ++ks) sacc[t] = MFMA16(cur.k[t][ks], qf[ks], sacc[t]); }
-                float s[2][4]; bool valid[2][4];
+        const int dsh = 2 * cfg, n = L >> dsh;
+        int rC[2], subC[2], j0C[2], qjC[2];
+        bf16x8 qf[2][2]; AttnState st[2]; KVRegs cur[2];
+#pragma unroll
+        for (int c = 0; c < 2; ++c) {
+            const int qt = 2 * wave + c;
+            rC[c] = (cfg == 0) ? 0 : (cfg == 1) ? (qt >> 2) : qt;
+            subC[c] = (cfg == 0) ? qt : (cfg == 1) ? (qt & 3) : 0;
+            j0C[c] = (p0 >> dsh) + 16 * subC[c]; qjC[c] = j0C[c] + fr;
+            const int qtok = seqbase + (qjC[c] << dsh) + rC[c];
+#pragma unroll
+            for (int ks = 0; ks < 2; ++ks) qf[c][ks] = *(const bf16x8*)(P + (size_t)qtok * NIN + P_DQ + 64 * h + 32 * ks + 8 * fq);
+#pragma unroll
+            for (int dt = 0; dt < 4; ++dt) st[c].o[dt] = (f32x4){0.f, 0.f, 0.f, 0.f};
+            st[c].m = -1e30f; st[c].l = 0.f;
+        }
+        int s_lo = 0, s_hi = 5;
+        while (s_lo < 4 && j0C[1] - 64 + 32 * s_lo + 32 <= 0) ++s_lo;
+        while (s_hi > s_lo + 1 && j0C[0] - 64 + 32 * (s_hi - 1) >= n) --s_hi;
+#pragma unroll
+        for (int c = 0; c < 2; ++c) { const int kb = j0C[c] - 64 + 32 * s_lo, rr_ = rC[c];
+            kv_load(cur[c], P, kcol, vcol, lane, fq, [&](int t) { const int kj = min(max(kb + 16 * t + fr, 0), n - 1); return seqbase + (kj << dsh) + rr_; },
+                    [&](int key) { const int kj = min(max(kb + key, 0), n - 1); return seqbase + (kj << dsh) + rr_; }); }
+        for (int sx = s_lo; sx < s_hi; ++sx) {
+            KVRegs nxt[2];
+#pragma unroll
+            for (int c = 0; c < 2; ++c) { const int kb2 = j0C[c] - 64 + 32 * min(sx + 1, s_hi - 1), rr_ = rC[c];
+                kv_load(nxt[c], P, kcol, vcol, lane, fq, [&](int t) { const int kj = min(max(kb2 + 16 * t + fr, 0), n - 1); return seqbase + (kj << dsh) + rr_; },
+                        [&](int key) { const int kj = min(max(kb2 + key, 0), n - 1); return seqbase + (kj << dsh) + rr_; }); }
+            attn_stage_v(vt[0], cur[0], lane); attn_stage_v(vt[1], cur[1], lane);
+            __builtin_amdgcn_wave_barrier();
+            bf16x8 pf[2]; float alpha[2];
+#pragma unroll
+            for (int c = 0; c < 2; ++c) {
+                const int kb = j0C[c] - 64 + 32 * sx;
+                f32x4 sacc[2]; attn_qk(sacc, cur[c], qf[c]);
+                float sc[2][4]; bool valid[2][4];
 #pragma unroll
                 for (int t = 0; t < 2; ++t)
 #pragma unroll
-                    for (int g = 0; g < 4; ++g) { const int kj = kb + 16 * t + 4 * fq + g; const int dist = abs(kj - qj);
+                    for (int g = 0; g < 4; ++g) { const int kj = kb + 16 * t + 4 * fq + g; const int dist = abs(kj - qjC[c]);
                         const bool v = (dist <= 64) && (kj >= 0) && (kj < n);
-                        valid[t][g] = v; s[t][g] = v ? sacc[t][g] * 0.125f - slope * (float)(dist << dsh) : -1e30f; }
-                attn_update(st, s, valid, vt, fr, fq);
-                cur = nxt;
+                        valid[t][g] = v; sc[t][g] = v ? sacc[t][g] * 0.125f - slope * (float)(dist << dsh) : -1e30f; }
+                attn_softmax(st[c], sc, valid, pf[c], alpha[c]);
             }
-            float l = st.l; l += __shfl_xor(l, 16); l += __shfl_xor(l, 32);
-            const int ql = ((16 * sub + fr) << dsh) + r;
-            const float mo = ML[ql], lo = LL[ql], mn = fmaxf(mo, st.m), a = __expf(mo - mn), b = __expf(st.m - mn);
+#pragma unroll
+            for (int c = 0; c < 2; ++c) attn_pv(st[c], pf[c], alpha[c], vt[c], fr, fq);
+            __builtin_amdgcn_wave_barrier();
+            cur[0] = nxt[0]; cur[1] = nxt[1];
+        }
+#pragma unroll
+        for (int c = 0; c < 2; ++c) {
+            float l = st[c].l; l += __shfl_xor(l, 16); l += __shfl_xor(l, 32);
+            const int ql = ((16 * subC[c] + fr) << dsh) + rC[c];
+            const float mo = ML[ql], lo = LL[ql], mn = fmaxf(mo, st[c].m), a = __expf(mo - mn), b = __expf(st[c].m - mn);
             LAS float* orow = OL + ql * DL_OLD + 4 * fq;
 #pragma unroll
-            for (int dt = 0; dt < 4; ++dt) { f32x4 ov = *(LAS f32x4*)(orow + 16 * dt); ov = ov * a + st.o[dt] * b; *(LAS f32x4*)(orow + 16 * dt) = ov; }
+            for (int dt = 0; dt < 4; ++dt) { f32x4 ov = *(LAS f32x4*)(orow + 16 * dt); ov = ov * a + st[c].o[dt] * b; *(LAS f32x4*)(orow + 16 * dt) = ov; }
             __builtin_amdgcn_wave_barrier();
             if (fq == 0) { ML[ql] = mn; LL[ql] = lo * a + l * b; }
+            __builtin_amdgcn_wave_barrier();
         }
         __syncthreads();
     }
@@ -645,19 +676,21 @@
     const float num = (l >= 1 ? e1 : 0.f) + (l >= 2 ? e2 : 0.f) + (l >= 3 ? e3 : 0.f);
     return num / (e0 + e1 + e2 + e3);
 }
-constexpr int HG_TOT_OFF = HG_T_OFF + 10 * HG_TB;
-constexpr int HG_LB_OFF = HG_TOT_OFF + 2048;
-__device__ __forceinline__ void hg_front(const bf16_t* P, int t0, int h, int l, const float* hg_lb_in, LAS unsigned char* lds) {
+constexpr int HG_LB_OFF = 155648;
+constexpr int HG_TOT_OFF = 157696;
+__device__ __forceinline__ void hg_lb_table(const float* hg_lb_in, int l, LAS unsigned char* lds) {
     const int tid = opaque_tid();
-    LAS float* LF = (LAS float*)(lds + HG_LF_OFF); LAS float* TOT = (LAS float*)(lds + HG_TOT_OFF); LAS float* LBS = (LAS float*)(lds + HG_LB_OFF);
-    if (tid < 128) LBS[tid] = hg_lb(hg_lb_in, tid >> 6, l, 64 * h + (tid & 63));
-    __syncthreads();
+    ((LAS float*)(lds + HG_LB_OFF))[tid] = hg_lb(hg_lb_in, (tid >> 6) & 1, l, 64 * (tid >> 7) + (tid & 63));
+    __syncthreads();
+}
+__device__ __forceinline__ void hg_front(const u32x4 (&wf)[2], int h, LAS unsigned char* lds) {
+    const int tid = opaque_tid();
+    LAS float* LF = (LAS float*)(lds + HG_LF_OFF); LAS float* TOT = (LAS float*)(lds + HG_TOT_OFF); const LAS float* LBS = (const LAS float*)(lds + HG_LB_OFF) + h * 128;
     {
         const int s = tid >> 3, i0 = 8 * (tid & 7);
 #pragma unroll
         for (int dir = 0; dir < 2; ++dir) {
-            const u32x4 w = *(const u32x4*)(P + (size_t)(t0 + s) * NIN + (dir ? P_FB : P_FF) + 64 * h + i0);
-            const unsigned ww[4] = {w.x, w.y, w.z, w.w};
+            const unsigned ww[4] = {wf[dir].x, wf[dir].y, wf[dir].z, wf[dir].w};
 #pragma unroll
             for (int j = 0; j < 4; ++j) {
                 const float lb0 = LBS[dir * 64 + i0 + 2 * j], lb1 = LBS[dir * 64 + i0 + 2 * j + 1];
@@ -682,29 +715,31 @@
     }
     __syncthreads();
 }
-__device__ __forceinline__ float hg_kk(LAS unsigned char* lds, int dir, int i, float x) { const float lb = ((LAS float*)(lds + HG_LB_OFF))[dir * 64 + i]; return (1.f - lb) * sigmoidf_(-x); }
-
-__device__ __forceinline__ void hgA_item(int item, const bf16_t* P, float* HGST, float* HGD, int l, const float* hg_lb_in, LAS unsigned char* lds) {
+__device__ __forceinline__ float hg_kk(LAS unsigned char* lds, int h, int dir, int i, float x) { const float lb = ((LAS float*)(lds + HG_LB_OFF))[(h * 2 + dir) * 64 + i]; return (1.f - lb) * sigmoidf_(-x); }
+
+__device__ __forceinline__ void hgA_item(int item, const bf16_t* P, float* HGST, float* HGD, LAS unsigned char* lds) {
     const int tid = opaque_tid(), lane = tid & 63, wave = tid >> 6, fr = lane & 15, fq = lane >> 4;
     const int cc = item >> 2, h = item & 3, t0 = cc * 64;
-    __syncthreads();
-    hg_front(P, t0, h, l, hg_lb_in, lds);
+    const int s = tid >> 3, i0 = 8 * (tid & 7);
+    u32x4 wf[2];
+    wf[0] = *(const u32x4*)(P + (size_t)(t0 + s) * NIN + P_FF + 64 * h + i0);
+    wf[1] = *(const u32x4*)(P + (size_t)(t0 + s) * NIN + P_FB + 64 * h + i0);
+    const u32x4 wv = *(const u32x4*)(P + (size_t)(t0 + s) * NIN + P_HI + 64 * h + i0);
+    __syncthreads();
+    hg_front(wf, h, lds);
     LAS float* LF = (LAS float*)(lds + HG_LF_OFF);
     LAS bf16_t* KD0 = (LAS bf16_t*)(lds + HG_T_OFF); LAS bf16_t* KD1 = (LAS bf16_t*)(lds + HG_T_OFF + HG_TB); LAS bf16_t* VT = (LAS bf16_t*)(lds + HG_T_OFF + 2 * HG_TB);
     {
-        const int s = tid >> 3, i0 = 8 * (tid & 7);
 #pragma unroll
         for (int dir = 0; dir < 2; ++dir) {
-            const u32x4 w = *(const u32x4*)(P + (size_t)(t0 + s) * NIN + (dir ? P_FB : P_FF) + 64 * h + i0);
-            const unsigned ww[4] = {w.x, w.y, w.z, w.w};
+            const unsigned ww[4] = {wf[dir].x, wf[dir].y, wf[dir].z, wf[dir].w};
             LAS bf16_t* KD = dir ? KD1 : KD0; const LAS float* A = LF + dir * 4096; const int slast = dir ? 0 : 63;
 #pragma unroll
             for (int j = 0; j < 8; ++j) { const int i = i0 + j; const float x = (j & 1) ? bfhi(ww[j >> 1]) : bflo(ww[j >> 1]);
-                const float kd = hg_kk(lds, dir, i, x) * __expf(A[slast * 64 + i] - A[s * 64 + i]);
+                const float kd = hg_kk(lds, h, dir, i, x) * __expf(A[slast * 64 + i] - A[s * 64 + i]);
                 KD[i * HG_TLD + s] = f2bf(kd); }
         }
-        const u32x4 w = *(const u32x4*)(P + (size_t)(t0 + s) * NIN + P_HI + 64 * h + i0);
-        const unsigned ww[4] = {w.x, w.y, w.z, w.w};
+        const unsigned ww[4] = {wv.x, wv.y, wv.z, wv.w};
 #pragma unroll
         for (int j = 0; j < 8; ++j) VT[(i0 + j) * HG_TLD + s] = (bf16_t)((j & 1) ? (ww[j >> 1] >> 16) : (ww[j >> 1] & 0xffffu));
         if (tid < 128) { const int dir = tid >> 6, i = tid & 63; HGD[((size_t)(cc * 4 + h) * 2 + dir) * 64 + i] = __expf(LF[dir * 4096 + (dir ? 0 : 63) * 64 + i]); }
@@ -742,21 +777,36 @@
         }
     }
 }
-__device__ __forceinline__ void hgC_item(int item, const bf16_t* P, bf16_t* BR, const float* HGST, int l, const float* hg_lb_in, const float* gnorm  , LAS unsigned char* lds) {
+__device__ __forceinline__ void hgC_item(int item, const bf16_t* P, bf16_t* BR, const float* HGST, const float* gnorm  , LAS unsigned char* lds) {
     const int tid = opaque_tid(), lane = tid & 63, wave = tid >> 6, fr = lane & 15, fq = lane >> 4;
     const int cc = item >> 2, h = item & 3, t0 = cc * 64;
-    __syncthreads();
-    hg_front(P, t0, h, l, hg_lb_in, lds);
+    const int s = tid >> 3, i0 = 8 * (tid & 7);
+    u32x4 wf[2];
+    wf[0] = *(const u32x4*)(P + (size_t)(t0 + s) * NIN + P_FF + 64 * h + i0);
+    wf[1] = *(const u32x4*)(P + (size_t)(t0 + s) * NIN + P_FB + 64 * h + i0);
+    const u32x4 wq = *(const u32x4*)(P + (size_t)(t0 + s) * NIN + P_HQ + 64 * h + i0);
+    const u32x4 wv = *(const u32x4*)(P + (size_t)(t0 + s) * NIN + P_HI + 64 * h + i0);
+    f32x4 stv[4];
+    { const int dir = tid >> 8, j = (tid >> 2) & 63, i4 = 16 * (tid & 3);
+      const float* src = HGST + ((size_t)(cc * 4 + h) * 2 + dir) * 4096 + j * 64 + i4;
+#pragma unroll
+      for (int q = 0; q < 4; ++q) stv[q] = *(const f32x4*)(src + 4 * q); }
+    unsigned gpre[4][4];
+    if (wave < 4) {
+#pragma unroll
+        for (int reg = 0; reg < 4; ++reg)
+#pragma unroll
+            for (int ni = 0; ni < 4; ++ni) gpre[reg][ni] = P[(size_t)(t0 + 16 * wave + 4 * fq + reg) * NIN + P_HGATE + 64 * h + 16 * ni + fr];
+    }
+    __syncthreads();
+    hg_front(wf, h, lds);
     LAS float* LF = (LAS float*)(lds + HG_LF_OFF);
 #define HGT(k) ((LAS bf16_t*)(lds + HG_T_OFF + (k) * HG_TB))
     {
-        const int s = tid >> 3, i0 = 8 * (tid & 7);
-        const u32x4 wq = *(const u32x4*)(P + (size_t)(t0 + s) * NIN + P_HQ + 64 * h + i0);
         const unsigned wqq[4] = {wq.x, wq.y, wq.z, wq.w};
 #pragma unroll
         for (int dir = 0; dir < 2; ++dir) {
-            const u32x4 w = *(const u32x4*)(P + (size_t)(t0 + s) * NIN + (dir ? P_FB : P_FF) + 64 * h + i0);
-            const unsigned ww[4] = {w.x, w.y, w.z, w.w};
+            const unsigned ww[4] = {wf[dir].x, wf[dir].y, wf[dir].z, wf[dir].w};
             const LAS float* A = LF + dir * 4096;
             u32x4 oq, ok, oe; unsigned* oqp = (unsigned*)&oq; unsigned* okp = (unsigned*)&ok; unsigned* oep = (unsigned*)&oe;
 #pragma unroll
@@ -765,19 +815,18 @@
                 for (int e = 0; e < 2; ++e) { const int i = i0 + 2 * j2 + e; const float x = e ? bfhi(ww[j2]) : bflo(ww[j2]); const float qs = siluf_(e ? bfhi(wqq[j2]) : bflo(wqq[j2]));
                     const float a = A[s * 64 + i], ref = A[32 * 64 + i];
                     const float d1 = fminf(fmaxf(a - ref, -80.f), 80.f);
-                    qt[e] = qs * __expf(d1); kt[e] = hg_kk(lds, dir, i, x) * __expf(-d1); qe[e] = qs * __expf(a); }
+                    qt[e] = qs * __expf(d1); kt[e] = hg_kk(lds, h, dir, i, x) * __expf(-d1); qe[e] = qs * __expf(a); }
                 oqp[j2] = pk2(qt[0], qt[1]); okp[j2] = pk2(kt[0], kt[1]); oep[j2] = pk2(qe[0], qe[1]); }
             *(LAS u32x4*)(HGT(0 + dir) + s * HG_TLD + i0) = oq; *(LAS u32x4*)(HGT(2 + dir) + s * HG_TLD + i0) = ok; *(LAS u32x4*)(HGT(4 + dir) + s * HG_TLD + i0) = oe;
         }
-        const u32x4 w = *(const u32x4*)(P + (size_t)(t0 + s) * NIN + P_HI + 64 * h + i0);
-        const unsigned ww[4] = {w.x, w.y, w.z, w.w};
+        const unsigned ww[4] = {wv.x, wv.y, wv.z, wv.w};
         LAS bf16_t* VT = HGT(6);
 #pragma unroll
         for (int j = 0; j < 8; ++j) VT[(i0 + j) * HG_TLD + s] = (bf16_t)((j & 1) ? (ww[j >> 1] >> 16) : (ww[j >> 1] & 0xffffu));
         { const int dir = tid >> 8, j = (tid >> 2) & 63, i4 = 16 * (tid & 3);
-          const float* src = HGST + ((size_t)(cc * 4 + h) * 2 + dir) * 4096 + j * 64 + i4; LAS bf16_t* dstp = HGT(8 + dir) + j * HG_TLD + i4;
-#pragma unroll
-          for (int q = 0; q < 2; ++q) { const f32x4 a = *(const f32x4*)(src + 8 * q), b = *(const f32x4*)(src + 8 * q + 4);
+          LAS bf16_t* dstp = HGT(8 + dir) + j * HG_TLD + i4;
+#pragma unroll
+          for (int q = 0; q < 2; ++q) { const f32x4 a = stv[2 * q], b = stv[2 * q + 1];
               u32x4 o; o.x = pk2(a[0], a[1]); o.y = pk2(a[2], a[3]); o.z = pk2(b[0], b[1]); o.w = pk2(b[2], b[3]); *(LAS u32x4*)(dstp + 8 * q) = o; } }
     }
     __syncthreads();
@@ -815,9 +864,9 @@
             float ss = acc[0][reg] * acc[0][reg] + acc[1][reg] * acc[1][reg] + acc[2][reg] * acc[2][reg] + acc[3][reg] * acc[3][reg];
             ss += __shfl_xor(ss, 1); ss += __shfl_xor(ss, 2); ss += __shfl_xor(ss, 4); ss += __shfl_xor(ss, 8);
             const float rn = rsqrtf(ss * (1.f / 64.f) + EPSV);
-            const bf16_t* gp = P + (size_t)(t0 + t) * NIN + P_HGATE + 64 * h; bf16_t* op = BR + (size_t)(t0 + t) * DM + 256 + 64 * h;
-#pragma unroll
-            for (int ni = 0; ni < 4; ++ni) { const int j = 16 * ni + fr; op[j] = f2bf(acc[ni][reg] * rn * gnorm[64 * h + j] * siluf_(bf2f(gp[j]))); } }
+            bf16_t* op = BR + (size_t)(t0 + t) * DM + 256 + 64 * h;
+#pragma unroll
+            for (int ni = 0; ni < 4; ++ni) { const int j = 16 * ni + fr; op[j] = f2bf(acc[ni][reg] * rn * gnorm[64 * h + j] * siluf_(bf2f(gpre[reg][ni]))); } }
     }
 #undef HGT
 }
@@ -854,7 +903,8 @@
     }
     nloc = mine > 0u ? mine : 1u; nx = cnt > 0u ? cnt : 1u;
 }
-__device__ __forceinline__ void xcd_barrier(const XcdBarrier& b) {
+__device__ __forceinline__ void xcd_barrier(unsigned* bar_in, volatile LAS unsigned* st_in) {
+    XcdBarrier b; b.bar = bar_in; b.st = st_in; b.x = xb_xcc_id();
     asm volatile("s_waitcnt vmcnt(0)" ::: "memory");
     __syncthreads();
     if (threadIdx.x == 0) {
@@ -883,7 +933,24 @@
     __syncthreads();
 }
 
-#define GRID_SYNC() xcd_barrier(xbar)
+#define GRID_SYNC() xcd_barrier((unsigned*)(p.ws + OFF_CTL), (volatile LAS unsigned*)(lds + LDS_BYTES - 16))
+#ifndef REP_DL
+#define REP_DL 1
+#endif
+#ifndef REP_HGA
+#define REP_HGA 1
+#endif
+#ifndef REP_NA
+#define REP_NA 1
+#endif
+#ifndef REP_SG
+#define REP_SG 1
+#endif
+#ifndef REP_HGC
+#define REP_HGC 1
+#endif
+#define REP_A (REP_DL > REP_HGA ? REP_DL : REP_HGA)
+#define REP_B (REP_NA > REP_SG ? REP_NA : REP_SG)
 #ifndef MIXREP
 #define MIXREP 1
 #endif
@@ -902,7 +969,7 @@
     volatile LAS unsigned* xst = (volatile LAS unsigned*)(lds + LDS_BYTES - 16);
     if (threadIdx.x == 0) { xst[0] = 0u; xst[1] = 0u; }
     __syncthreads();
-    const XcdBarrier xbar = xcd_barrier_post((unsigned*)(ws + OFF_CTL), xst);
+    (void)xcd_barrier_post((unsigned*)(ws + OFF_CTL), xst);
 #ifndef SKIP_PRO
     phase_prologue(p, lds);
 #endif
@@ -919,29 +986,54 @@
             phase_norm_mod(l == 0 ? xin : X, l == 0 ? X : nullptr, H, p.in[6] + l * DM, modl + 0, modl + 1024, L, bbase);
             GRID_SYNC();
 #ifndef SKIP_G1
-            { SchedStd S; S.to.init(TC / 256, NIN / 256, G, c); S.A = (const char*)H; S.B = (const char*)(ws + OFF_WIN) + (size_t)l * NIN * DM * 2; S.atile = 256 * DM * 2; S.btile = 256 * DM * 2; S.nt = DM / 64;
+            { SchedStd S; S.to.init(TC / 256, (G == 256) ? NIN / 256 - 1 : NIN / 256, G, c); S.skip_pn = (G == 256) ? (P_HGATE / 256) : 1000; S.A = (const char*)H; S.B = (const char*)(ws + OFF_WIN) + (size_t)l * NIN * DM * 2; S.atile = 256 * DM * 2; S.btile = 256 * DM * 2; S.nt = DM / 64;
               EpiProj E; E.O = P; E.ldc = NIN;
               pg8::gemm_phase(lds, DM, DM, S, E); }
             #endif
             GRID_SYNC();
             for (int rep = 0; rep < MIXREP; ++rep) {
 #ifndef SKIP_MIX1
+            hg_lb_table(p.in[14], l, lds);
+            for (int rr_ = 0; rr_ < REP_A; ++rr_)
             for (int it = c; it < 256 + 1024; it += G) {
-                if (it < 256) dl_item(it, P, BR, L, lds);
-                else hgA_item(it - 256, P, HGST, HGD, l, p.in[14], lds);
+                if (it >= 256 && rr_ >= REP_HGA) continue;
+                if (it < 256 && rr_ >= REP_DL) continue;
+                if (it < 256) { int item = it;
+                    if (G == 256) { const int x = it & 7, y = it >> 3, spans = L >> 8, q = x + 8 * (y / spans), span = y % spans;
+                        item = (((q >> 2) * spans + span) << 2) | (q & 3); }
+                    dl_item(item, P, BR, L, lds); }
+                else hgA_item(it - 256, P, HGST, HGD, lds);
             }
             #endif
             GRID_SYNC();
 #ifndef SKIP_MIX2
             hgB_phase(HGST, HGD, L);
-            for (int it = c; it < 512 + 512; it += G) {
-                if (it < 512) { __syncthreads(); na_item(it, P, BR, p.in[13] + (size_t)l * 4 * 15 * 31, L, lds); }
-                else sg_item(it - 512, P, BR, (const bf16_t*)(ws + OFF_SGW) + (size_t)l * 4 * 128 * 128, p.in[16] + l * 256, p.in[17] + l * 256, p.in[19] + l * 512, lds);
+            if (G == 256) {
+                __syncthreads(); na_item((c & 7) * 32 + (c >> 3), P, BR, p.in[13] + (size_t)l * 4 * 15 * 31, L, lds);
+                const int y = c >> 3, x = c & 7;
+                if ((y & 3) == 0) {
+                    __syncthreads();
+                    SchedOne S; S.pm = (y >> 2) * 8 + x; S.pn = P_HGATE / 256; S.nt = DM / 64;
+                    S.A = (const char*)H + (size_t)S.pm * (256 * DM * 2); S.B = (const char*)(ws + OFF_WIN) + ((size_t)l * NIN + P_HGATE) * DM * 2;
+                    EpiProj E; E.O = P; E.ldc = NIN;
+                    pg8::gemm_phase(lds, DM, DM, S, E);
+                } else {
+                    const int rank = (y - (y >> 2) - 1) * 8 + x;
+                    for (int it = rank; it < 512; it += 192)
+                        sg_item(it, P, BR, (const bf16_t*)(ws + OFF_SGW) + (size_t)l * 4 * 128 * 128, p.in[16] + l * 256, p.in[17] + l * 256, p.in[19] + l * 512, lds);
+                }
+            } else {
+                for (int it = c; it < 256 + 512; it += G) {
+                    if (it < 256) { __syncthreads(); na_item(it, P, BR, p.in[13] + (size_t)l * 4 * 15 * 31, L, lds); }
+                    else sg_item(it - 256, P, BR, (const bf16_t*)(ws + OFF_SGW) + (size_t)l * 4 * 128 * 128, p.in[16] + l * 256, p.in[17] + l * 256, p.in[19] + l * 512, lds);
+                }
             }
             #endif
             GRID_SYNC();
 #ifndef SKIP_MIX3
-            for (int it = c; it < 1024; it += G) hgC_item(it, P, BR, HGST, l, p.in[14], p.in[15] + l * 256, lds);
+            hg_lb_table(p.in[14], l, lds);
+            for (int rr_ = 0; rr_ < REP_HGC; ++rr_)
+            for (int it = c; it < 1024; it += G) hgC_item(it, P, BR, HGST, p.in[15] + l * 256, lds);
             #endif
             GRID_SYNC();
             }
@@ -952,7 +1044,7 @@
             #endif
             GRID_SYNC();
 #ifndef SKIP_WO
-            { SchedStd S; S.to.init(TC / 256, DM / 256, G, c); S.A = (const char*)MG; S.B = (const char*)(ws + OFF_WO) + (size_t)l * DM * DM * 2; S.atile = 256 * DM * 2; S.btile = 256 * DM * 2; S.nt = DM / 64;
+            { SchedStd S; S.to.init(TC / 256, DM / 256, G, c); S.skip_pn = 1000; S.A = (const char*)MG; S.B = (const char*)(ws + OFF_WO) + (size_t)l * DM * DM * 2; S.atile = 256 * DM * 2; S.btile = 256 * DM * 2; S.nt = DM / 64;
               EpiRes E; E.X = X; E.gm = modl + 2048; E.L = L; E.bbase = bbase;
               pg8::gemm_phase(lds, DM, DM, S, E); }
             #endif
@@ -960,13 +1052,13 @@
             phase_norm_mod(X, nullptr, H, p.in[7] + l * DM, modl + 3072, modl + 4096, L, bbase);
             GRID_SYNC();
 #ifndef SKIP_F1
-            { SchedStd S; S.to.init(TC / 256, 2 * DFF / 256, G, c); S.A = (const char*)H; S.B = (const char*)(ws + OFF_WGU) + (size_t)l * 2 * DFF * DM * 2; S.atile = 256 * DM * 2; S.btile = 256 * DM * 2; S.nt = DM / 64;
+            { SchedStd S; S.to.init(TC / 256, 2 * DFF / 256, G, c); S.skip_pn = 1000; S.A = (const char*)H; S.B = (const char*)(ws + OFF_WGU) + (size_t)l * 2 * DFF * DM * 2; S.atile = 256 * DM * 2; S.btile = 256 * DM * 2; S.nt = DM / 64;
               EpiAct E; E.O = ACT;
               pg8::gemm_phase(lds, DM, DM, S, E); }
             #endif
             GRID_SYNC();
 #ifndef SKIP_F2
-            { SchedStd S; S.to.init(TC / 256, DM / 256, G, c); S.A = (const char*)ACT; S.B = (const char*)(ws + OFF_WD) + (size_t)l * DM * DFF * 2; S.atile = (size_t)256 * DFF * 2; S.btile = (size_t)256 * DFF * 2; S.nt = DFF / 64;
+            { SchedStd S; S.to.init(TC / 256, DM / 256, G, c); S.skip_pn = 1000; S.A = (const char*)ACT; S.B = (const char*)(ws + OFF_WD) + (size_t)l * DM * DFF * 2; S.atile = (size_t)256 * DFF * 2; S.btile = (size_t)256 * DFF * 2; S.nt = DFF / 64;
               EpiRes E; E.X = X; E.gm = modl + 5120; E.L = L; E.bbase = bbase;
               pg8::gemm_phase(lds, DFF, DFF, S, E); }
             #endif
```

Measured after the change: 12.18 ms. No clear change (-1.9%).
